# Kernel optimization log

Measured on AMD Instinct MI355X. Metric: run time of the kernel, lower is better.

## Reference

```python
"""Hybrid parallel-head-group backbone block (DEPTH layers) for a flow-matching generator over latent tokens.

Inputs:  x (BATCH, SEQ, D_MODEL) noisy latent tokens on a grid of width GRID_W (row = t // GRID_W, col = t % GRID_W);
         c (BATCH, D_MODEL) conditioning vector; ctx (BATCH, CTX_LEN, D_MODEL) un-noised context prefix tokens;
         c_ctx (D_MODEL,) learned modulation vector used for the context tokens; per-layer weights stacked on a
         leading DEPTH axis.
Output:  latent stream (BATCH, SEQ, D_MODEL) after the final RMSNorm.

Each layer: adaLN-modulated RMSNorm -> one combined input projection whose columns are partitioned among four
parallel head groups (bidirectional gated DeltaNet | windowed GQA with sink | chunked spatial-gating MLP |
bidirectional mLSTM) -> concatenation over head groups -> one output projection -> gated residual; then an
adaLN-modulated squared-ReLU MLP with gated residual. Context and latent tokens share all weights.
"""
import math
import jax
import jax.numpy as jnp
from jax import lax

D_MODEL = 1024
BATCH = 8
SEQ = 2048
DEPTH = 4

CTX_LEN = 256
GRID_W = 64
HEAD_DIM = 64
D_MIX = D_MODEL
GROUP_W = D_MIX // 4
N_GROUP_HEADS = GROUP_W // HEAD_DIM
N_DIR = 2
NORM_EPS = 1e-6
N_MOD = 6
GDN_HEADS = N_GROUP_HEADS
GDN_CONV = 5
GDN_CHUNK = 64
SWA_Q_HEADS = N_GROUP_HEADS
SWA_KV_HEADS = 2
SWA_WINDOW = 128
SWA_BLOCK = 128
ROPE_THETA = 10000.0
GMLP_GROUPS = N_GROUP_HEADS
GMLP_CHUNK = 128
MLSTM_HEADS = N_GROUP_HEADS
MLSTM_CHUNK = 64
D_FF = 4 * D_MODEL

IN_SPLITS = (GROUP_W, GROUP_W, GROUP_W, GROUP_W, N_DIR * GDN_HEADS, N_DIR * GDN_HEADS,
             GROUP_W, SWA_KV_HEADS * HEAD_DIM, SWA_KV_HEADS * HEAD_DIM,
             GROUP_W, GROUP_W,
             GROUP_W, GROUP_W, GROUP_W, GROUP_W, N_DIR * MLSTM_HEADS, N_DIR * MLSTM_HEADS)
D_IN = sum(IN_SPLITS)


def rmsnorm(x, w):
    xf = x.astype(jnp.float32)
    y = xf * lax.rsqrt(jnp.mean(xf * xf, axis=-1, keepdims=True) + NORM_EPS)
    return (y * w.astype(jnp.float32)).astype(x.dtype)


def l2norm(x):
    xf = x.astype(jnp.float32)
    return xf * lax.rsqrt(jnp.sum(xf * xf, axis=-1, keepdims=True) + NORM_EPS)


def heads(t, n):
    return t.reshape(t.shape[:-1] + (n, t.shape[-1] // n))


def split_cols(z):
    out, start = [], 0
    for size in IN_SPLITS:
        out.append(z[..., start:start + size])
        start += size
    return out


def modulate(h, shift, scale):
    return h * (1 + scale) + shift


def dwconv_centred(x, w):
    k, ch = w.shape
    return lax.conv_general_dilated(x, w[:, None, :].astype(x.dtype), window_strides=(1,),
                                    padding=[(k // 2, k // 2)], dimension_numbers=('NWC', 'WIO', 'NWC'),
                                    feature_group_count=ch)


def to_chunks(t, chunk):
    bsz, length, h = t.shape[:3]
    t = t.astype(jnp.float32).reshape((bsz, length // chunk, chunk, h) + t.shape[3:])
    return jnp.moveaxis(t, (1, 3), (0, 2))


def from_chunks(t):
    t = jnp.moveaxis(t, (0, 2), (1, 3))
    return t.reshape((t.shape[0], t.shape[1] * t.shape[2]) + t.shape[3:])


def gdn_scan(q, k, v, g, beta, state):
    '''Chunked gated delta rule. q,k (B,L,H,dk) l2-normalised, v (B,L,H,dv), g log-decay (B,L,H),
    beta (B,L,H), state (B,H,dk,dv): S_t = a_t (I - b_t k_t k_t^T) S_{t-1} + b_t k_t v_t^T, o_t = S_t^T q_t.'''
    dk, dv = q.shape[-1], v.shape[-1]
    q = to_chunks(q, GDN_CHUNK) * dk ** -0.5
    k = to_chunks(k, GDN_CHUNK)
    v = to_chunks(v, GDN_CHUNK)
    g = to_chunks(g, GDN_CHUNK)
    beta = to_chunks(beta, GDN_CHUNK)
    idx = jnp.arange(GDN_CHUNK)
    incl = idx[:, None] >= idx[None, :]
    strict = idx[:, None] > idx[None, :]
    gcum = jnp.cumsum(g, axis=-1)
    decay = jnp.exp(jnp.where(incl, gcum[..., :, None] - gcum[..., None, :], -jnp.inf))
    kbeta = k * beta[..., None]
    a = jnp.where(strict, jnp.einsum('nbhik,nbhjk->nbhij', kbeta, k) * decay, 0.0)
    rhs = jnp.concatenate([v * beta[..., None], kbeta * jnp.exp(gcum)[..., None]], axis=-1)
    sol = lax.linalg.triangular_solve(a + jnp.eye(GDN_CHUNK, dtype=jnp.float32), rhs,
                                      left_side=True, lower=True)
    u, w = sol[..., :dv], sol[..., dv:]
    attn = jnp.einsum('nbhik,nbhjk->nbhij', q, k) * decay
    q_dec = q * jnp.exp(gcum)[..., None]
    k_dec = k * jnp.exp(gcum[..., -1:] - gcum)[..., None]
    g_last = jnp.exp(gcum[..., -1])

    def step(s, inp):
        u_c, w_c, attn_c, q_c, k_c, gl_c = inp
        v_new = u_c - jnp.einsum('bhck,bhkv->bhcv', w_c, s)
        o = jnp.einsum('bhck,bhkv->bhcv', q_c, s) + jnp.einsum('bhij,bhjv->bhiv', attn_c, v_new)
        s = s * gl_c[..., None, None] + jnp.einsum('bhck,bhcv->bhkv', k_c, v_new)
        return s, o

    state, o = lax.scan(step, state, (u, w, attn, q_dec, k_dec, g_last))
    return from_chunks(o), state


def mlstm_scan(q, k, v, ig, fg, state):
    '''Chunkwise-parallel stabilised mLSTM. q,k (B,L,H,dk), v (B,L,H,dv), ig/fg gate pre-activations (B,L,H),
    state = (C (B,H,dk,dv), n (B,H,dk), m (B,H)); h_t = (C_t q_t) / max(|n_t.q_t|, 1) in stabilised units.'''
    dk = q.shape[-1]
    q = to_chunks(q, MLSTM_CHUNK) * dk ** -0.5
    k = to_chunks(k, MLSTM_CHUNK)
    v = to_chunks(v, MLSTM_CHUNK)
    ig = to_chunks(ig, MLSTM_CHUNK)
    logf = jax.nn.log_sigmoid(to_chunks(fg, MLSTM_CHUNK))
    idx = jnp.arange(MLSTM_CHUNK)
    incl = idx[:, None] >= idx[None, :]
    b = jnp.cumsum(logf, axis=-1)
    dmat = jnp.where(incl, b[..., :, None] - b[..., None, :] + ig[..., None, :], -jnp.inf)
    dmax = jnp.max(dmat, axis=-1)
    qk = jnp.einsum('nbhik,nbhjk->nbhij', q, k)
    b_last = b[..., -1]
    w_state = b[..., -1:] - b + ig
    w_state_max = jnp.max(w_state, axis=-1)

    def step(carry, inp):
        c_mem, n_vec, m = carry
        q_c, k_c, v_c, b_c, d_c, dmax_c, qk_c, ws_c, wsmax_c, bl_c = inp
        inter = b_c + m[..., None]
        m_t = jnp.maximum(inter, dmax_c)
        s = qk_c * jnp.exp(d_c - m_t[..., None])
        w_inter = jnp.exp(inter - m_t)
        num = (w_inter[..., None] * jnp.einsum('bhck,bhkv->bhcv', q_c, c_mem)
               + jnp.einsum('bhij,bhjv->bhiv', s, v_c))
        den = w_inter * jnp.einsum('bhck,bhk->bhc', q_c, n_vec) + jnp.sum(s, axis=-1)
        h = num / jnp.maximum(jnp.abs(den), jnp.exp(-m_t))[..., None]
        m_new = jnp.maximum(bl_c + m, wsmax_c)
        carry_decay = jnp.exp(bl_c + m - m_new)
        k_w = k_c * jnp.exp(ws_c - m_new[..., None])[..., None]
        c_mem = carry_decay[..., None, None] * c_mem + jnp.einsum('bhck,bhcv->bhkv', k_w, v_c)
        n_vec = carry_decay[..., None] * n_vec + jnp.sum(k_w, axis=-2)
        return (c_mem, n_vec, m_new), h

    state, h = lax.scan(step, state, (q, k, v, b, dmat, dmax, qk, w_state, w_state_max, b_last))
    return from_chunks(h), state


def bidirectional_prefixed(scan_fn, ctx_seq, ctx_gates, lat_seq, lat_gates, state0):
    '''Per direction: scan the context from state0, then scan the latent tokens from that direction's final
    context state. Gate tensors are (B, L, N_DIR, H); direction d uses slice d. Outputs summed over directions.'''
    out_x, out_c = 0.0, 0.0
    for d in range(N_DIR):
        flip = (lambda t: jnp.flip(t, axis=1)) if d == 1 else (lambda t: t)
        c_args = [flip(t) for t in ctx_seq] + [flip(gt[:, :, d]) for gt in ctx_gates]
        x_args = [flip(t) for t in lat_seq] + [flip(gt[:, :, d]) for gt in lat_gates]
        o_c, ctx_state = scan_fn(*c_args, state0)
        o_x, _ = scan_fn(*x_args, ctx_state)
        out_c = out_c + flip(o_c)
        out_x = out_x + flip(o_x)
    return out_x, out_c


def gdn_mixer(lat, cx, conv_w, a_log, dt_bias, norm_w):
    dtype = lat[0].dtype

    def branch(q, k, v, a, b):
        qkv = jax.nn.silu(dwconv_centred(jnp.concatenate([q, k, v], axis=-1), conv_w))
        q, k, v = jnp.split(qkv, 3, axis=-1)
        g = -jnp.exp(a_log.astype(jnp.float32)) * jax.nn.softplus(
            heads(a.astype(jnp.float32), N_DIR) + dt_bias.astype(jnp.float32))
        beta = jax.nn.sigmoid(heads(b.astype(jnp.float32), N_DIR))
        seq = (l2norm(heads(q, GDN_HEADS)), l2norm(heads(k, GDN_HEADS)), heads(v, GDN_HEADS))
        return seq, (g, beta)

    (sx, gx), (sc, gcx) = branch(*lat[:3], *lat[4:]), branch(*cx[:3], *cx[4:])
    state0 = jnp.zeros((lat[0].shape[0], GDN_HEADS, HEAD_DIM, HEAD_DIM), jnp.float32)
    ox, oc = bidirectional_prefixed(gdn_scan, sc, gcx, sx, gx, state0)

    def finish(o, z):
        o = rmsnorm(o, norm_w) * jax.nn.silu(heads(z.astype(jnp.float32), GDN_HEADS))
        return o.reshape(o.shape[:2] + (GROUP_W,)).astype(dtype)

    return finish(ox, lat[3]), finish(oc, cx[3])


def axial_rope(length, dtype):
    rows = length // GRID_W
    row = jnp.repeat(jnp.arange(rows), GRID_W).astype(jnp.float32)
    col = (jnp.arange(rows * GRID_W) % GRID_W).astype(jnp.float32)
    n_freq = HEAD_DIM // 4
    inv = jnp.power(ROPE_THETA, -jnp.arange(n_freq, dtype=jnp.float32) / n_freq)
    ang = jnp.concatenate([row[:, None] * inv, col[:, None] * inv], axis=-1)
    return jnp.cos(ang)[:, None, :].astype(dtype), jnp.sin(ang)[:, None, :].astype(dtype)


def apply_rope(t, cos, sin):
    half = t.shape[-1] // 2
    t1, t2 = t[..., :half], t[..., half:]
    return jnp.concatenate([t1 * cos - t2 * sin, t1 * sin + t2 * cos], axis=-1)


def sink_softmax(sink_logit, scores):
    sk = jnp.broadcast_to(sink_logit, scores.shape[:-1] + (1,))
    return jax.nn.softmax(jnp.concatenate([sk, scores], axis=-1), axis=-1)[..., 1:]


def banded_window_attention(q, k, v, kc, vc, sink):
    bsz, length, hq, dh = q.shape
    hkv = k.shape[2]
    grp = hq // hkv
    blk = SWA_BLOCK
    nb = length // blk
    scale = dh ** -0.5
    qb = q.reshape(bsz, nb, blk, hkv, grp, dh)

    def band(t):
        tp = jnp.pad(t, ((0, 0), (blk, blk), (0, 0), (0, 0))).reshape(bsz, nb + 2, blk, hkv, dh)
        return jnp.concatenate([tp[:, :-2], tp[:, 1:-1], tp[:, 2:]], axis=2)

    kb, vb = band(k), band(v)
    s_loc = jnp.einsum('bnqhgd,bnkhd->bnhgqk', qb, kb).astype(jnp.float32) * scale
    s_ctx = jnp.einsum('bnqhgd,bchd->bnhgqc', qb, kc).astype(jnp.float32) * scale
    qi = jnp.arange(blk)[:, None]
    kj = jnp.arange(3 * blk)[None, :]
    kpos = jnp.arange(nb)[:, None, None] * blk + kj[None] - blk
    mask = (jnp.abs(kj - blk - qi) <= SWA_WINDOW)[None] & (kpos >= 0) & (kpos < length)
    s_loc = jnp.where(mask[None, :, None, None], s_loc, -jnp.inf)
    sk = sink.astype(jnp.float32).reshape(hkv, grp)[None, None, :, :, None, None]
    p = sink_softmax(sk, jnp.concatenate([s_loc, s_ctx], axis=-1)).astype(v.dtype)
    p_loc, p_ctx = p[..., :3 * blk], p[..., 3 * blk:]
    o = (jnp.einsum('bnhgqk,bnkhd->bnqhgd', p_loc, vb)
         + jnp.einsum('bnhgqc,bchd->bnqhgd', p_ctx, vc))
    return o.reshape(bsz, length, hq * dh)


def context_attention(qc, kc, vc, sink):
    bsz, lc, hq, dh = qc.shape
    hkv = kc.shape[2]
    grp = hq // hkv
    q = qc.reshape(bsz, lc, hkv, grp, dh)
    s = jnp.einsum('bqhgd,bkhd->bhgqk', q, kc).astype(jnp.float32) * dh ** -0.5
    sk = sink.astype(jnp.float32).reshape(hkv, grp)[None, :, :, None, None]
    p = sink_softmax(sk, s).astype(vc.dtype)
    return jnp.einsum('bhgqk,bkhd->bqhgd', p, vc).reshape(bsz, lc, hq * dh)


def swa_mixer(lat, cx, sink):
    qx, kx, vx = lat
    qc, kc, vc = cx
    cos, sin = axial_rope(qx.shape[1], qx.dtype)
    qx = apply_rope(heads(qx, SWA_Q_HEADS), cos, sin)
    kx = apply_rope(heads(kx, SWA_KV_HEADS), cos, sin)
    kc, vc = heads(kc, SWA_KV_HEADS), heads(vc, SWA_KV_HEADS)
    o_x = banded_window_attention(qx, kx, heads(vx, SWA_KV_HEADS), kc, vc, sink)
    o_c = context_attention(heads(qc, SWA_Q_HEADS), kc, vc, sink)
    return o_x, o_c


def gmlp_mixer(u, v, w_s, b_s, norm_w):
    bsz, length, _ = u.shape
    n = length // GMLP_CHUNK
    u = jax.nn.gelu(u)
    v = rmsnorm(jax.nn.gelu(v), norm_w)
    vb = v.reshape(bsz, n, GMLP_CHUNK, GMLP_GROUPS, GROUP_W // GMLP_GROUPS)
    mixed = jnp.einsum('gpq,bnqgd->bnpgd', w_s, vb) + b_s.T[None, None, :, :, None]
    return u * mixed.reshape(bsz, length, GROUP_W)


def mlstm_mixer(lat, cx, ig_bias, fg_bias, norm_w):
    dtype = lat[0].dtype

    def branch(q, k, v, i, f):
        seq = (heads(q, MLSTM_HEADS), heads(k, MLSTM_HEADS), heads(v, MLSTM_HEADS))
        gates = (heads(i.astype(jnp.float32), N_DIR) + ig_bias.astype(jnp.float32),
                 heads(f.astype(jnp.float32), N_DIR) + fg_bias.astype(jnp.float32))
        return seq, gates

    (sx, gx), (sc, gcx) = branch(*lat[:3], *lat[4:]), branch(*cx[:3], *cx[4:])
    bsz = lat[0].shape[0]
    state0 = (jnp.zeros((bsz, MLSTM_HEADS, HEAD_DIM, HEAD_DIM), jnp.float32),
              jnp.zeros((bsz, MLSTM_HEADS, HEAD_DIM), jnp.float32),
              jnp.zeros((bsz, MLSTM_HEADS), jnp.float32))
    hx, hc = bidirectional_prefixed(mlstm_scan, sc, gcx, sx, gx, state0)

    def finish(h, o):
        h = rmsnorm(h, norm_w.reshape(MLSTM_HEADS, HEAD_DIM)).reshape(h.shape[:2] + (GROUP_W,))
        return (jax.nn.sigmoid(o.astype(jnp.float32)) * h).astype(dtype)

    return finish(hx, lat[3]), finish(hc, cx[3])


def token_mixing(hx, hc, w_in, gdn_conv_w, gdn_a_log, gdn_dt_bias, gdn_norm_w, swa_sink,
                 gmlp_w_s, gmlp_b_s, gmlp_norm_w, mlstm_ig_bias, mlstm_fg_bias, mlstm_norm_w):
    zx = split_cols(hx @ w_in)
    zc = split_cols(hc @ w_in)
    a_x, a_c = gdn_mixer(zx[0:6], zc[0:6], gdn_conv_w, gdn_a_log, gdn_dt_bias, gdn_norm_w)
    b_x, b_c = swa_mixer(zx[6:9], zc[6:9], swa_sink)
    c_x = gmlp_mixer(zx[9], zx[10], gmlp_w_s, gmlp_b_s, gmlp_norm_w)
    c_c = gmlp_mixer(zc[9], zc[10], gmlp_w_s, gmlp_b_s, gmlp_norm_w)
    d_x, d_c = mlstm_mixer(zx[11:17], zc[11:17], mlstm_ig_bias, mlstm_fg_bias, mlstm_norm_w)
    mix_x = jnp.concatenate([a_x, b_x, c_x, d_x], axis=-1)
    mix_c = jnp.concatenate([a_c, b_c, c_c, d_c], axis=-1)
    return mix_x, mix_c


def channel_mlp(h, w1, w2):
    return jnp.square(jax.nn.relu(h @ w1)) @ w2


def setup_inputs(seed: int = 0) -> dict:
    key = jax.random.key(seed)
    ks = iter(jax.random.split(key, 32))
    f32 = jnp.float32

    def nrm(shape, s):
        return jax.random.normal(next(ks), shape, f32) * s

    x = nrm((BATCH, SEQ, D_MODEL), 1.0)
    c = nrm((BATCH, D_MODEL), 1.0)
    ctx = nrm((BATCH, CTX_LEN, D_MODEL), 1.0)
    c_ctx = nrm((D_MODEL,), 1.0)
    ada_w = nrm((DEPTH, D_MODEL, N_MOD * D_MODEL), 0.5 * D_MODEL ** -0.5)
    ada_b = nrm((DEPTH, N_MOD * D_MODEL), 0.02)
    norm1_w = 1.0 + nrm((DEPTH, D_MODEL), 0.02)
    norm2_w = 1.0 + nrm((DEPTH, D_MODEL), 0.02)
    w_in = nrm((DEPTH, D_MODEL, D_IN), D_MODEL ** -0.5)
    w_out = nrm((DEPTH, D_MIX, D_MODEL), D_MIX ** -0.5)
    gdn_conv_w = nrm((DEPTH, GDN_CONV, 3 * GROUP_W), GDN_CONV ** -0.5)
    gdn_a_log = jnp.log(jax.random.uniform(next(ks), (DEPTH, N_DIR, GDN_HEADS), f32, 1.0, 16.0))
    dt = jnp.exp(jax.random.uniform(next(ks), (DEPTH, N_DIR, GDN_HEADS), f32,
                                    math.log(1e-3), math.log(1e-1)))
    gdn_dt_bias = dt + jnp.log(-jnp.expm1(-dt))
    gdn_norm_w = 1.0 + nrm((DEPTH, HEAD_DIM), 0.02)
    swa_sink = nrm((DEPTH, SWA_Q_HEADS), 1.0)
    gmlp_w_s = nrm((DEPTH, GMLP_GROUPS, GMLP_CHUNK, GMLP_CHUNK), GMLP_CHUNK ** -0.5)
    gmlp_b_s = 1.0 + nrm((DEPTH, GMLP_GROUPS, GMLP_CHUNK), 0.02)
    gmlp_norm_w = 1.0 + nrm((DEPTH, GROUP_W), 0.02)
    mlstm_ig_bias = nrm((DEPTH, N_DIR, MLSTM_HEADS), 0.1)
    mlstm_fg_bias = 3.0 + 3.0 * jax.random.uniform(next(ks), (DEPTH, N_DIR, MLSTM_HEADS), f32)
    mlstm_norm_w = 1.0 + nrm((DEPTH, GROUP_W), 0.02)
    mlp_w1 = nrm((DEPTH, D_MODEL, D_FF), D_MODEL ** -0.5)
    mlp_w2 = nrm((DEPTH, D_FF, D_MODEL), D_FF ** -0.5)
    final_norm_w = 1.0 + nrm((D_MODEL,), 0.02)
    return {'x': x, 'c': c, 'ctx': ctx, 'c_ctx': c_ctx, 'ada_w': ada_w, 'ada_b': ada_b,
            'norm1_w': norm1_w, 'norm2_w': norm2_w, 'w_in': w_in, 'w_out': w_out,
            'gdn_conv_w': gdn_conv_w, 'gdn_a_log': gdn_a_log, 'gdn_dt_bias': gdn_dt_bias,
            'gdn_norm_w': gdn_norm_w, 'swa_sink': swa_sink, 'gmlp_w_s': gmlp_w_s, 'gmlp_b_s': gmlp_b_s,
            'gmlp_norm_w': gmlp_norm_w, 'mlstm_ig_bias': mlstm_ig_bias, 'mlstm_fg_bias': mlstm_fg_bias,
            'mlstm_norm_w': mlstm_norm_w, 'mlp_w1': mlp_w1, 'mlp_w2': mlp_w2, 'final_norm_w': final_norm_w}


def reference(x, c, ctx, c_ctx, ada_w, ada_b, norm1_w, norm2_w, w_in, w_out, gdn_conv_w, gdn_a_log,
              gdn_dt_bias, gdn_norm_w, swa_sink, gmlp_w_s, gmlp_b_s, gmlp_norm_w, mlstm_ig_bias,
              mlstm_fg_bias, mlstm_norm_w, mlp_w1, mlp_w2, final_norm_w):
    for l in range(DEPTH):
        last = l == DEPTH - 1
        mod_x = jnp.split((jax.nn.silu(c) @ ada_w[l] + ada_b[l])[:, None, :], N_MOD, axis=-1)
        mod_c = jnp.split((jax.nn.silu(c_ctx) @ ada_w[l] + ada_b[l])[None, None, :], N_MOD, axis=-1)
        hx = modulate(rmsnorm(x, norm1_w[l]), mod_x[0], mod_x[1])
        hc = modulate(rmsnorm(ctx, norm1_w[l]), mod_c[0], mod_c[1])
        mix_x, mix_c = token_mixing(hx, hc, w_in[l], gdn_conv_w[l], gdn_a_log[l], gdn_dt_bias[l],
                                    gdn_norm_w[l], swa_sink[l], gmlp_w_s[l], gmlp_b_s[l], gmlp_norm_w[l],
                                    mlstm_ig_bias[l], mlstm_fg_bias[l], mlstm_norm_w[l])
        x = x + mod_x[2] * (mix_x @ w_out[l])
        x = x + mod_x[5] * channel_mlp(modulate(rmsnorm(x, norm2_w[l]), mod_x[3], mod_x[4]),
                                       mlp_w1[l], mlp_w2[l])
        if not last:
            ctx = ctx + mod_c[2] * (mix_c @ w_out[l])
            ctx = ctx + mod_c[5] * channel_mlp(modulate(rmsnorm(ctx, norm2_w[l]), mod_c[3], mod_c[4]),
                                               mlp_w1[l], mlp_w2[l])
    return rmsnorm(x, final_norm_w)
```

## Files before the change

kernel.hip:

```cpp
#include <hip/hip_runtime.h>
#include <cstdio>
#include <cstdint>
#ifndef MK_PER_PHASE
#define MK_PER_PHASE 0
#endif
#define PROBE_KIND -1
#define PROBE_SUB 0
namespace pg8 {
#define PG8_LAS __attribute__((address_space(3)))
typedef unsigned short bf16_t;
typedef short bf16x8 __attribute__((ext_vector_type(8)));
typedef float f32x4 __attribute__((ext_vector_type(4)));
typedef unsigned u32x4 __attribute__((ext_vector_type(4)));
constexpr int BM = 256, BK = 64, HALF = 128, HTB = HALF * BK * 2  , STAGE_BYTES = 8 * HTB, NXCD = 8, WGM = 8;

__host__ __device__ __forceinline__ int lds_byte(int r, int c) { const int st = (r >> 4) * 2 + (c >> 5), rr = r & 15, cc = c & 31, ob = rr * 64 + cc * 2; return st * 1024 + (ob ^ (((ob >> 9) & 1) << 5)); }
__host__ __device__ __forceinline__ void stage_rc(int b, int& R, int& C) { const int st = b / 1024, sb = b % 1024, swz = sb ^ (((sb >> 9) & 1) << 5); R = (st >> 1) * 16 + swz / 64; C = (st & 1) * 32 + (swz % 64) / 2; }
__host__ __device__ __forceinline__ int perm32(int rho) { const int n = rho >> 4, i = rho & 15; return 8 * (i >> 2) + 4 * n + (i & 3); }

struct Unit { int pm, pn, kofs, nt, slab; };
struct Gemm { const bf16_t* A; const bf16_t* Bt; int M, N, K, lda, ldb; };

struct StaticOrder {
    int nM, nN, nwg, G, c, ntk, nsp, nsplit, kslice, pm0;
    __host__ __device__ void init(int M, int N, int K, int G_, int c_) { nM = M / BM; nN = N / BM; nwg = nM * nN; G = G_; c = c_; ntk = K / BK; nsp = 0; nsplit = 1; kslice = K; pm0 = nM; }
    __host__ __device__ void add_split(int npanels, int nsplit_, int K) { nsplit = nsplit_; kslice = K / nsplit_; nsp = npanels * nN * nsplit_; }
    __host__ __device__ void map(long L, Unit& u) const {
        int wgid = (int)L; { const int q = nwg / NXCD, r = nwg % NXCD, xcd = wgid % NXCD, off = wgid / NXCD; wgid = (xcd < r ? xcd * (q + 1) : r * (q + 1) + (xcd - r) * q) + off; }
        const int nig = WGM * nN, gid = wgid / nig, fm = gid * WGM, gsz = (nM - fm) < WGM ? (nM - fm) : WGM;
        u.pm = fm + ((wgid % nig) % gsz); u.pn = (wgid % nig) / gsz; u.kofs = 0; u.nt = ntk; u.slab = 0;
    }
    __host__ __device__ bool next(int i, Unit& u) const {
        const long L = (long)i * G + c;
        if (L < nwg) { map(L, u); return true; }
        const long J = L - nwg; if (J >= nsp) return false;
        const int ks = (int)(J % nsplit), tile = (int)(J / nsplit);
        u.pn = tile % nN; u.pm = pm0 + tile / nN; u.kofs = ks * kslice; u.nt = kslice / BK; u.slab = ks + 1; return true;
    }
    __device__ __forceinline__ void a_ready(const Unit&) const {}
    __device__ __forceinline__ void done(const Unit&) const {}
};

__device__ __forceinline__ unsigned cvt_pk_bf16(float lo, float hi) { unsigned r; asm volatile("v_cvt_pk_bf16_f32 %0, %1, %2" : "=v"(r) : "v"(lo), "v"(hi)); return r; }

template <int ACT  > struct EpiBf16 {
    static constexpr bool PERM = true, AFTER_DRAIN = false;
    bf16_t* O; int ldc;
    __device__ __forceinline__ void operator()(const f32x4 (&acc)[2][2][4][2], const Unit& u, int wr, int wc, int fr, int fq) const {
        const int row0 = u.pm * BM + wr * 64 + fr; const int col0 = u.pn * BM + wc * 32 + 8 * fq;
#pragma unroll
        for (int ai = 0; ai < 2; ++ai)
#pragma unroll
            for (int m = 0; m < 4; ++m) { bf16_t* rowp = O + (size_t)(row0 + ai * HALF + m * 16) * ldc + col0;
#pragma unroll
                for (int bj = 0; bj < 2; ++bj) { f32x4 v0 = acc[ai][bj][m][0], v1 = acc[ai][bj][m][1];
                    if (ACT == 1) {
#pragma unroll
                        for (int e = 0; e < 4; ++e) { float a = fmaxf(v0[e], 0.f), b = fmaxf(v1[e], 0.f); v0[e] = a * a; v1[e] = b * b; } }
                    u32x4 w; w.x = cvt_pk_bf16(v0[0], v0[1]); w.y = cvt_pk_bf16(v0[2], v0[3]); w.z = cvt_pk_bf16(v1[0], v1[1]); w.w = cvt_pk_bf16(v1[2], v1[3]);
                    *(u32x4*)(rowp + bj * HALF) = w; } }
    }
};

struct EpiResid {
    static constexpr bool PERM = false, AFTER_DRAIN = false;
    float* xlat; float* xctx; const float* gmod; float* slab;
    __device__ __forceinline__ void operator()(const f32x4 (&acc)[2][2][4][2], const Unit& u, int wr, int wc, int fr, int fq) const {
        if (u.slab) {
            float* sb = slab + (size_t)(u.slab - 1) * 2048 * 1024 + (size_t)(u.pm - 64) * BM * 1024 + u.pn * BM + wc * 32 + 4 * fq;
#pragma unroll
            for (int ai = 0; ai < 2; ++ai)
#pragma unroll
                for (int m = 0; m < 4; ++m) { float* rowp = sb + (size_t)(ai * HALF + wr * 64 + m * 16 + fr) * 1024;
#pragma unroll
                    for (int bj = 0; bj < 2; ++bj)
#pragma unroll
                        for (int n = 0; n < 2; ++n) *(f32x4*)(rowp + bj * HALF + n * 16) = acc[ai][bj][m][n]; }
            return;
        }
        const int bm = u.pm < 64 ? (u.pm >> 3) : 8;
        float* base = u.pm < 64 ? xlat + (size_t)u.pm * BM * 1024 : xctx + (size_t)(u.pm - 64) * BM * 1024;
        const float* g = gmod + bm * 6144;
        const int col0 = u.pn * BM + wc * 32 + 4 * fq;
        f32x4 gv[2][2];
#pragma unroll
        for (int bj = 0; bj < 2; ++bj)
#pragma unroll
            for (int n = 0; n < 2; ++n) gv[bj][n] = *(const f32x4*)(g + col0 + bj * HALF + n * 16);
#pragma unroll
        for (int ai = 0; ai < 2; ++ai)
#pragma unroll
            for (int m = 0; m < 4; ++m) { float* rowp = base + (size_t)(ai * HALF + wr * 64 + m * 16 + fr) * 1024 + col0;
                f32x4 xv[2][2];
#pragma unroll
                for (int bj = 0; bj < 2; ++bj)
#pragma unroll
                    for (int n = 0; n < 2; ++n) xv[bj][n] = *(const f32x4*)(rowp + bj * HALF + n * 16);
#pragma unroll
                for (int bj = 0; bj < 2; ++bj)
#pragma unroll
                    for (int n = 0; n < 2; ++n) *(f32x4*)(rowp + bj * HALF + n * 16) = xv[bj][n] + gv[bj][n] * acc[ai][bj][m][n];
                if (m & 1) asm volatile("" ::: "memory"); }
    }
};

template <class Epi, class Sched, bool ALIGN_EPI = false, bool SP2 = false>
__device__ __forceinline__ void gemm_phase(PG8_LAS unsigned char* lds, const Gemm g, const Sched& S, const Epi& E, int tid_in) {
    int tid_o = tid_in; asm volatile("" : "+v"(tid_o)); const int tid = tid_o, wid = __builtin_amdgcn_readfirstlane(tid >> 6), lane = tid & 63, wr = wid >> 2, wc = wid & 3, fr = lane & 15, fq = lane >> 4;
    const int lda = g.lda, ldb = g.ldb;
    unsigned voffA[2], voffB[2];
#pragma unroll
    for (int i = 0; i < 2; ++i) { int R, C; stage_rc(tid * 16 + i * 8192, R, C); const int Rb = Epi::PERM ? ((R & ~31) + perm32(R & 31)) : R;
        voffA[i] = (unsigned)(R * lda + C) * 2u; voffB[i] = (unsigned)(Rb * ldb + C) * 2u; }
    const size_t kstep = (size_t)(BK * 2);
    const size_t hstepA = (size_t)HALF * lda * 2, hstepB = (size_t)HALF * ldb * 2;
    const size_t tstepA = 2 * hstepA, tstepB = 2 * hstepB;
    const unsigned ldsw = (unsigned)wid * 1024u;
    const int aoff = lds_byte(wr * 64 + fr, fq * 8), boff = lds_byte(wc * 32 + fr, fq * 8);
#define PG8_SA(b, h) (((b) * 2 + (h)) * HTB)
#define PG8_SB(b, h) ((4 + (b) * 2 + (h)) * HTB)
#define PG8_STAGE(bufoff, gbase, voff) do { _Pragma("unroll") for (int _i = 0; _i < 2; ++_i) \
        __builtin_amdgcn_global_load_lds((const unsigned*)((const char*)(gbase) + (voff)[_i]), (PG8_LAS unsigned*)(lds + (bufoff) + ldsw + _i * 8192), 16, 0, 0); } while (0)
#define PG8_LDA(dst, b, h) do { _Pragma("unroll") for (int m = 0; m < 4; ++m) _Pragma("unroll") for (int k = 0; k < 2; ++k) dst[m][k] = *(const PG8_LAS bf16x8*)(lds + PG8_SA(b, h) + aoff + m * 2048 + k * 1024); } while (0)
#define PG8_LDB(dst, b, h) do { _Pragma("unroll") for (int n = 0; n < 2; ++n) _Pragma("unroll") for (int k = 0; k < 2; ++k) dst[n][k] = *(const PG8_LAS bf16x8*)(lds + PG8_SB(b, h) + boff + n * 2048 + k * 1024); } while (0)
#define PG8_MMA(ai, bj, At, Bt) do { __builtin_amdgcn_s_setprio(1); _Pragma("unroll") for (int m = 0; m < 4; ++m) _Pragma("unroll") for (int n = 0; n < 2; ++n) _Pragma("unroll") for (int k = 0; k < 2; ++k) \
        acc[ai][bj][m][n] = __builtin_amdgcn_mfma_f32_16x16x32_bf16(Bt[n][k], At[m][k], acc[ai][bj][m][n], 0, 0, 0); __builtin_amdgcn_s_setprio(0); } while (0)
#define PG8_WAIT_V(n) asm volatile("s_waitcnt vmcnt(" #n ")" ::: "memory")
#define PG8_WAIT_L(n) asm volatile("s_waitcnt lgkmcnt(" #n ")" ::: "memory")
#define PG8_BAR __builtin_amdgcn_s_barrier()
#define PG8_SCHED __builtin_amdgcn_sched_barrier(0)
    Unit cur, nxt; int ui = 0;
    if (!S.next(0, cur)) return;
    f32x4 acc[2][2][4][2];
#pragma unroll
    for (int a = 0; a < 2; ++a)
#pragma unroll
        for (int b = 0; b < 2; ++b)
#pragma unroll
            for (int m = 0; m < 4; ++m)
#pragma unroll
                for (int n = 0; n < 2; ++n) acc[a][b][m][n] = (f32x4){0.f, 0.f, 0.f, 0.f};
    bf16x8 At[4][2], B0[2][2], B1[2][2];
    const char* cA = (const char*)g.A + (size_t)cur.pm * tstepA + (size_t)cur.kofs * 2; const char* cB = (const char*)g.Bt + (size_t)cur.pn * tstepB + (size_t)cur.kofs * 2;
    S.a_ready(cur);
    if constexpr (SP2) {
        PG8_STAGE(PG8_SB(0, 0), cB, voffB); PG8_STAGE(PG8_SB(0, 1), cB + hstepB, voffB); PG8_STAGE(PG8_SA(0, 0), cA, voffA); PG8_STAGE(PG8_SA(0, 1), cA + hstepA, voffA);
        if (wr == 1) PG8_BAR;
        PG8_WAIT_V(2); PG8_BAR;
        PG8_STAGE(PG8_SB(1, 0), cB + kstep, voffB); PG8_STAGE(PG8_SA(1, 0), cA + kstep, voffA); PG8_STAGE(PG8_SB(1, 1), cB + hstepB + kstep, voffB);
        PG8_WAIT_V(6); PG8_BAR;
    } else {
        PG8_STAGE(PG8_SB(0, 0), cB, voffB); PG8_STAGE(PG8_SA(0, 0), cA, voffA); PG8_STAGE(PG8_SB(0, 1), cB + hstepB, voffB); PG8_STAGE(PG8_SA(0, 1), cA + hstepA, voffA);
        if (wr == 1) PG8_BAR;
        PG8_WAIT_V(4); PG8_BAR;
        PG8_STAGE(PG8_SB(1, 0), cB + kstep, voffB); PG8_STAGE(PG8_SA(1, 0), cA + kstep, voffA); PG8_STAGE(PG8_SB(1, 1), cB + hstepB + kstep, voffB);
        PG8_WAIT_V(6); PG8_BAR;
    }
    for (;;) {
        const bool has_next = S.next(ui + 1, nxt);
        const char* nA = has_next ? (const char*)g.A + (size_t)nxt.pm * tstepA + (size_t)nxt.kofs * 2 : cA; const char* nB = has_next ? (const char*)g.Bt + (size_t)nxt.pn * tstepB + (size_t)nxt.kofs * 2 : cB;
        const int nt = cur.nt;
        for (int t = 0; t < nt; t += 2) {
            const bool last = (t == nt - 2);
            const char* a1 = cA + (size_t)(t + 1) * kstep;
            const char* a2 = last ? nA : cA + (size_t)(t + 2) * kstep; const char* b2 = last ? nB : cB + (size_t)(t + 2) * kstep;
            const char* a3 = a2 + kstep; const char* b3 = b2 + kstep;
            if (last && has_next) S.a_ready(nxt);
            if constexpr (SP2) {
            PG8_LDB(B0, 0, 0); PG8_LDB(B1, 0, 1); PG8_SCHED; PG8_LDA(At, 0, 0); PG8_STAGE(PG8_SA(1, 1), a1 + hstepA, voffA);
            PG8_WAIT_V(8); PG8_WAIT_L(0); PG8_BAR; PG8_MMA(0, 0, At, B0); PG8_MMA(0, 1, At, B1); PG8_BAR; PG8_SCHED;
            PG8_LDA(At, 0, 1); PG8_STAGE(PG8_SB(0, 0), b2, voffB); PG8_STAGE(PG8_SB(0, 1), b2 + hstepB, voffB); PG8_STAGE(PG8_SA(0, 0), a2, voffA);
            PG8_WAIT_V(8); PG8_WAIT_L(0); PG8_BAR; PG8_MMA(1, 0, At, B0); PG8_MMA(1, 1, At, B1); PG8_BAR; PG8_SCHED;
            PG8_LDB(B0, 1, 0); PG8_LDB(B1, 1, 1); PG8_SCHED; PG8_LDA(At, 1, 0); PG8_STAGE(PG8_SA(0, 1), a2 + hstepA, voffA);
            PG8_WAIT_V(8); PG8_WAIT_L(0); PG8_BAR; PG8_MMA(0, 0, At, B0); PG8_MMA(0, 1, At, B1); PG8_BAR; PG8_SCHED;
            PG8_LDA(At, 1, 1); PG8_STAGE(PG8_SB(1, 0), b3, voffB); PG8_STAGE(PG8_SB(1, 1), b3 + hstepB, voffB); PG8_STAGE(PG8_SA(1, 0), a3, voffA);
            PG8_WAIT_V(8); PG8_WAIT_L(0); PG8_BAR; PG8_MMA(1, 0, At, B0); PG8_MMA(1, 1, At, B1); PG8_BAR; PG8_SCHED;
            } else {
            PG8_LDB(B0, 0, 0); PG8_SCHED; PG8_LDA(At, 0, 0); PG8_STAGE(PG8_SA(1, 1), a1 + hstepA, voffA);
            PG8_WAIT_L(8); PG8_BAR; PG8_WAIT_L(0); PG8_MMA(0, 0, At, B0); PG8_BAR; PG8_SCHED;
            PG8_LDB(B1, 0, 1); PG8_STAGE(PG8_SB(0, 0), b2, voffB);
            PG8_BAR; PG8_WAIT_L(0); PG8_MMA(0, 1, At, B1); PG8_BAR;
            PG8_LDA(At, 0, 1); PG8_STAGE(PG8_SA(0, 0), a2, voffA);
            PG8_BAR; PG8_WAIT_L(0); PG8_MMA(1, 0, At, B0); PG8_BAR; PG8_SCHED;
            PG8_STAGE(PG8_SB(0, 1), b2 + hstepB, voffB);
            PG8_WAIT_V(6); PG8_BAR; PG8_MMA(1, 1, At, B1); PG8_BAR;
            PG8_LDB(B0, 1, 0); PG8_SCHED; PG8_LDA(At, 1, 0); PG8_STAGE(PG8_SA(0, 1), a2 + hstepA, voffA);
            PG8_WAIT_L(8); PG8_BAR; PG8_WAIT_L(0); PG8_MMA(0, 0, At, B0); PG8_BAR; PG8_SCHED;
            PG8_LDB(B1, 1, 1); PG8_STAGE(PG8_SB(1, 0), b3, voffB);
            PG8_BAR; PG8_WAIT_L(0); PG8_MMA(0, 1, At, B1); PG8_BAR;
            PG8_LDA(At, 1, 1); PG8_STAGE(PG8_SA(1, 0), a3, voffA);
            PG8_BAR; PG8_WAIT_L(0); PG8_MMA(1, 0, At, B0); PG8_BAR; PG8_SCHED;
            PG8_STAGE(PG8_SB(1, 1), b3 + hstepB, voffB);
            PG8_WAIT_V(6); PG8_BAR; PG8_MMA(1, 1, At, B1); PG8_BAR;
            }
        }
        if constexpr (ALIGN_EPI) { if (wr == 0) PG8_BAR; }
        if constexpr (!Epi::AFTER_DRAIN) { E(acc, cur, wr, wc, fr, fq); S.done(cur); }
        if (!has_next) break;
#pragma unroll
        for (int a = 0; a < 2; ++a)
#pragma unroll
            for (int b = 0; b < 2; ++b)
#pragma unroll
                for (int m = 0; m < 4; ++m)
#pragma unroll
                    for (int n = 0; n < 2; ++n) acc[a][b][m][n] = (f32x4){0.f, 0.f, 0.f, 0.f};
        cur = nxt; cA = nA; cB = nB; ++ui;
        if constexpr (ALIGN_EPI) { if (wr == 1) PG8_BAR; }
    }
    PG8_WAIT_V(0);
    if constexpr (!ALIGN_EPI) { if (wr == 0) PG8_BAR; }
    PG8_BAR;
    if constexpr (Epi::AFTER_DRAIN) { E.fused(acc, cur, wr, wc, fr, fq, lds, wid, lane); S.done(cur); }
#undef PG8_SA
#undef PG8_SB
#undef PG8_STAGE
#undef PG8_LDA
#undef PG8_LDB
#undef PG8_MMA
#undef PG8_WAIT_V
#undef PG8_WAIT_L
#undef PG8_BAR
#undef PG8_SCHED
}
}
constexpr int NWAVES = 8;
constexpr int NB = 8, SEQ = 2048, CTXL = 256, D = 1024, DEPTH = 4, FF = 4096;
constexpr int MLAT = NB * SEQ, MCTX = NB * CTXL, MALL = MLAT + MCTX;
constexpr int ZW = 3328;
constexpr int ZC_GQ = 0, ZC_GK = 256, ZC_GV = 512, ZC_GZ = 768, ZC_SQ = 1024, ZC_SK = 1280, ZC_SV = 1408, ZC_MU = 1536, ZC_MV = 1792,
              ZC_LQ = 2048, ZC_LK = 2304, ZC_LV = 2560, ZC_LO = 2816, ZC_GA = 3072, ZC_GB = 3080, ZC_LI = 3088, ZC_LF = 3096;
constexpr float EPS = 1e-6f;
constexpr size_t MiB = 1u << 20;
constexpr size_t WS_CTL = 0, CTL_ZERO_BYTES = 65536;
constexpr size_t WS_MOD = 1 * MiB;
constexpr size_t WS_WIN = 2 * MiB, WS_WOUT = 9 * MiB, WS_W1 = 11 * MiB, WS_W2 = 19 * MiB, WS_WSP = 27 * MiB;
constexpr size_t WS_CHS = 27 * MiB + 512 * 1024;
constexpr size_t WS_GLG = 27 * MiB + 768 * 1024;
constexpr size_t WS_XC = 29 * MiB;
constexpr size_t WS_H = 37 * MiB;
constexpr size_t WS_MIX = 73 * MiB;
constexpr size_t WS_Z = 109 * MiB;
constexpr size_t WS_PG = 226 * MiB;
constexpr size_t WS_PM = 298 * MiB;
constexpr size_t WS_HID = 109 * MiB;
constexpr size_t WS_SLAB = 254 * MiB;
constexpr size_t WS_END = 343 * MiB;
constexpr int NSPLIT_OUT = 4, NSPLIT_2 = 8;
constexpr int CW_BAR = 1024;
constexpr int LDS_BYTES = 147456;
constexpr int MISC_OFF = 131072 + 8192;

#define LAS __attribute__((address_space(3)))
typedef unsigned short bf16_t;
typedef unsigned v4u __attribute__((ext_vector_type(4)));
typedef unsigned v2u __attribute__((ext_vector_type(2)));
typedef float f32x4 __attribute__((ext_vector_type(4)));
typedef short bf16x8 __attribute__((ext_vector_type(8)));
#define LDS_WAIT() asm volatile("s_waitcnt lgkmcnt(0)" ::: "memory")
#define VM_WAIT() asm volatile("s_waitcnt vmcnt(0)" ::: "memory")
__device__ __forceinline__ unsigned f2bf(float f) { unsigned u = __builtin_bit_cast(unsigned, f); return (u + 0x7fffu + ((u >> 16) & 1u)) >> 16; }
__device__ __forceinline__ unsigned pk2(float lo, float hi) { return f2bf(lo) | (f2bf(hi) << 16); }
__device__ __forceinline__ float bf2f(unsigned v) { return __builtin_bit_cast(float, v << 16); }
__device__ __forceinline__ float bflo(unsigned w) { return __builtin_bit_cast(float, w << 16); }
__device__ __forceinline__ float bfhi(unsigned w) { return __builtin_bit_cast(float, w & 0xffff0000u); }
__device__ __forceinline__ float wave_sum(float v) {
#pragma unroll
    for (int o = 1; o < 64; o <<= 1) v += __shfl_xor(v, o);
    return v;
}
__device__ __forceinline__ float frcp(float x) { return __builtin_amdgcn_rcpf(x); }
__device__ __forceinline__ float frsq(float x) { return __builtin_amdgcn_rsqf(x); }
__device__ __forceinline__ float fexp(float x) { return __builtin_amdgcn_exp2f(x * 1.4426950408889634f); }
__device__ __forceinline__ float flog1p(float y) { return y < 0.02f ? y * (1.0f - y * (0.5f - y * (0.33333333f - 0.25f * y))) : __builtin_amdgcn_logf(1.0f + y) * 0.6931471805599453f; }
__device__ __forceinline__ float sigmoidf_(float x) { return frcp(1.f + fexp(-x)); }
__device__ __forceinline__ float siluf_(float x) { return x * frcp(1.f + fexp(-x)); }
__device__ __forceinline__ float softplusf_(float x) { return x > 20.f ? x : flog1p(fexp(x)); }
__device__ __forceinline__ float logsigf_(float x) { return x >= 0.f ? -flog1p(fexp(-x)) : x - flog1p(fexp(x)); }
__device__ __forceinline__ float geluf_(float x) { const float u = 0.7978845608028654f * (x + 0.044715f * x * x * x); const float th = 1.0f - 2.0f * frcp(1.0f + fexp(2.0f * u)); return 0.5f * x * (1.f + th); }
template <int KS> __device__ __forceinline__ f32x4 mma_ll(const LAS bf16_t* A, int lda, const LAS bf16_t* Bt, int ldb, f32x4 acc, int lane) {
    const LAS bf16_t* ap = A + (lane & 15) * lda + 8 * (lane >> 4);
    const LAS bf16_t* bp = Bt + (lane & 15) * ldb + 8 * (lane >> 4);
#pragma unroll
    for (int ks = 0; ks < KS; ++ks) {
        const bf16x8 a = *(const LAS bf16x8*)(ap + 32 * ks); const bf16x8 b = *(const LAS bf16x8*)(bp + 32 * ks);
        acc = __builtin_amdgcn_mfma_f32_16x16x32_bf16(a, b, acc, 0, 0, 0);
    }
    return acc;
}
__device__ __forceinline__ v2u pack4(const f32x4 v) { v2u r; r.x = pk2(v[0], v[1]); r.y = pk2(v[2], v[3]); return r; }
__device__ __forceinline__ f32x4 unpack4(const v2u w) { f32x4 r; r[0] = bflo(w.x); r[1] = bfhi(w.x); r[2] = bflo(w.y); r[3] = bfhi(w.y); return r; }
__device__ __forceinline__ int chunk_row0(int b, int cidx) { return cidx < 4 ? MLAT + b * CTXL + cidx * 64 : b * SEQ + (cidx - 4) * 64; }

#define XB_TMO      128
#define XB_XCNT(j)  (256  + 64 * (j))
#define XB_XSUB(j)  (1280 + 64 * (j))
#define XB_XGEN(j)  (2304 + 64 * (j))
#define XB_TOP      3328
#define XB_TOPGEN   3392
#define XCD_BAR_WORDS 3456
#define XB_SPIN_CAP (1u << 18)

__device__ __forceinline__ unsigned xb_ld(unsigned* p)              { return __hip_atomic_load(p, __ATOMIC_RELAXED, __HIP_MEMORY_SCOPE_AGENT); }
__device__ __forceinline__ unsigned xb_add(unsigned* p, unsigned v) { return __hip_atomic_fetch_add(p, v, __ATOMIC_RELAXED, __HIP_MEMORY_SCOPE_AGENT); }
__device__ __forceinline__ unsigned xb_xcc_id() { return (unsigned)__builtin_amdgcn_s_getreg((3 << 11) | 20) & 0xFu; }
#define XB_SPIN(cond, bar) do { unsigned _sp = 0; while (cond) { __builtin_amdgcn_s_sleep(1); \
    if ((++_sp & 255u) == 0u) { if (xb_ld(&(bar)[XB_TMO])) break; if (_sp > XB_SPIN_CAP) { atomicAdd(&(bar)[XB_TMO], 1u); break; } } } } while (0)

struct XcdBarrier {
    unsigned* bar; unsigned x;
    volatile LAS unsigned* st;
};

__device__ __forceinline__ XcdBarrier xcd_barrier_post(unsigned* bar, volatile LAS unsigned* st, int tid) {
    XcdBarrier b; b.bar = bar; b.x = xb_xcc_id(); b.st = st;
    if (tid == 0) (void)xb_add(&bar[XB_XCNT(b.x)], 1u);
    return b;
}
__device__ __forceinline__ void xcd_barrier_complete(unsigned* bar, unsigned x, unsigned& nloc, unsigned& nx) {
    const unsigned G = gridDim.x * gridDim.y * gridDim.z;
    unsigned sum, cnt, mine, sp = 0u;
    for (;;) {
        sum = 0u; cnt = 0u; mine = 0u;
#pragma unroll
        for (unsigned j = 0; j < 16; ++j) { const unsigned c = xb_ld(&bar[XB_XCNT(j)]); sum += c; cnt += (c > 0u) ? 1u : 0u; mine = (j == x) ? c : mine; }
        if (sum == G) break;
        __builtin_amdgcn_s_sleep(1);
        if ((++sp & 255u) == 0u) { if (xb_ld(&bar[XB_TMO])) break; if (sp > XB_SPIN_CAP) { atomicAdd(&bar[XB_TMO], 1u); break; } }
    }
    nloc = mine > 0u ? mine : 1u; nx = cnt > 0u ? cnt : 1u;
}

__device__ __forceinline__ void xcd_barrier(const XcdBarrier& b, int tid) {
    asm volatile("s_waitcnt vmcnt(0)" ::: "memory");
    __syncthreads();
    if (tid == 0) {
        unsigned* bar = b.bar;
        __builtin_amdgcn_s_waitcnt(0);
        unsigned nloc = b.st[0], nx = b.st[1];
        if (nloc == 0u) { xcd_barrier_complete(bar, b.x, nloc, nx); b.st[0] = nloc; b.st[1] = nx; }
        const unsigned old = xb_add(&bar[XB_XSUB(b.x)], 1u);
        const unsigned gen = old / nloc;
        if (old + 1u == (gen + 1u) * nloc) {
            __builtin_amdgcn_fence(__ATOMIC_RELEASE, "agent");
            asm volatile("s_waitcnt vmcnt(0)" ::: "memory");
            const unsigned og = xb_add(&bar[XB_TOP], 1u);
            const unsigned tg = og / nx;
            if (og + 1u == (tg + 1u) * nx) xb_add(&bar[XB_TOPGEN], 1u);
            else XB_SPIN(xb_ld(&bar[XB_TOPGEN]) == tg, bar);
            __builtin_amdgcn_fence(__ATOMIC_ACQUIRE, "agent");
            xb_add(&bar[XB_XGEN(b.x)], 1u);
            asm volatile("s_waitcnt vmcnt(0)" ::: "memory");
        } else {
            XB_SPIN(xb_ld(&bar[XB_XGEN(b.x)]) == gen, bar);
            __builtin_amdgcn_fence(__ATOMIC_ACQUIRE, "agent");
            asm volatile("s_waitcnt vmcnt(0)" ::: "memory");
        }
    }
    __syncthreads();
}

struct Frame {
    LAS unsigned char* lds;
    int wave, G, gw, NGW;
    const float *x, *c, *ctx, *cctx, *ada_w, *ada_b, *norm1_w, *norm2_w, *w_in, *w_out, *conv_w, *a_log, *dt_bias, *gdn_norm_w, *sink, *w_s, *b_s,
                *gmlp_norm_w, *ig_bias, *fg_bias, *mlstm_norm_w, *w1, *w2, *final_w;
    float* out; unsigned char* ws;
    float *MOD, *XC, *CHS, *GLG, *GLM, *WI, *PEND, *SLAB;
    bf16_t *WIN, *WOUT, *W1, *W2, *WSP, *H, *MIX, *Z, *PG, *PM, *HID;
};

__device__ __forceinline__ int fresh_lane() { int t; asm volatile("v_mbcnt_lo_u32_b32 %0, -1, 0\n\tv_mbcnt_hi_u32_b32 %0, -1, %0" : "=v"(t)); return t; }
__device__ __forceinline__ void phase_mod(const Frame& F) {
    LAS float* sact = (LAS float*)F.lds;
    const int lane0 = fresh_lane(), tid0 = F.wave * 64 + lane0;
    for (int i = tid0; i < 9 * 1024; i += NWAVES * 64) { const float v = i < 8192 ? F.c[i] : F.cctx[i - 8192]; sact[i] = v * frcp(1.f + fexp(-v)); }
    __syncthreads();
    for (int task = F.gw; task < DEPTH * 384; task += F.NGW) {
        const int lane = fresh_lane();
        const int l = task / 384, cg = task % 384, col = cg * 16 + (lane & 15), kq = lane >> 4;
        const float* w = F.ada_w + (size_t)l * 1024 * 6144 + col;
        float acc[9];
#pragma unroll
        for (int b = 0; b < 9; ++b) acc[b] = 0.f;
#pragma unroll 4
        for (int k = kq; k < 1024; k += 4) { const float wv = w[(size_t)k * 6144];
#pragma unroll
            for (int b = 0; b < 9; ++b) acc[b] += sact[b * 1024 + k] * wv; }
#pragma unroll
        for (int b = 0; b < 9; ++b) { acc[b] += __shfl_xor(acc[b], 16); acc[b] += __shfl_xor(acc[b], 32); }
        if (kq == 0) { const float bias = F.ada_b[l * 6144 + col];
#pragma unroll
            for (int b = 0; b < 9; ++b) F.MOD[(l * 9 + b) * 6144 + col] = acc[b] + bias; }
    }
    __syncthreads();
}

__device__ __forceinline__ void transpose_item(const float* W, int K, int N, int Ndst, bf16_t* WT, LAS float* scr, int item, int lane, bool remap) {
    const int nblk = Ndst / 32, kb = item / nblk, nb = item % nblk, k0 = 64 * kb, n0 = 32 * nb;
    const int n = n0 + (lane & 31);
    const int src = remap ? (n < 1024 ? n : n < 3072 ? n + 16 : n < 3088 ? n - 2048 : n < 3104 ? n : -1) : n;
#pragma unroll 8
    for (int i = 0; i < 32; ++i) { const int kk = 2 * i + (lane >> 5); scr[kk * 33 + (lane & 31)] = src >= 0 ? W[(size_t)(k0 + kk) * N + src] : 0.f; }
    LDS_WAIT(); asm volatile("" ::: "memory");
    const int c = lane & 7;
#pragma unroll
    for (int j = 0; j < 4; ++j) { const int nn = (lane >> 3) + 8 * j; const LAS float* s = scr + (8 * c) * 33 + nn;
        v4u o; o.x = pk2(s[0 * 33], s[1 * 33]); o.y = pk2(s[2 * 33], s[3 * 33]); o.z = pk2(s[4 * 33], s[5 * 33]); o.w = pk2(s[6 * 33], s[7 * 33]);
        *(v4u*)(WT + (size_t)(n0 + nn) * K + k0 + 8 * c) = o; }
    LDS_WAIT(); asm volatile("" ::: "memory");
}
__device__ __forceinline__ void convert_weights(const Frame& F, int l) {
    LAS float* scr = (LAS float*)(F.lds + F.wave * 16384);
    constexpr int I_IN = 16 * (ZW / 32), I_OUT = 16 * 32, I_1 = 16 * 128, I_2 = 64 * 32, I_S = 128;
    for (int it = F.gw; it < I_IN + I_OUT + I_1 + I_2 + I_S; it += F.NGW) {
        int r = it; const int lane = fresh_lane();
        if (r < I_IN) { transpose_item(F.w_in + (size_t)l * 1024 * 3104, 1024, 3104, ZW, F.WIN, scr, r, lane, true); continue; } r -= I_IN;
        if (r < I_OUT) { transpose_item(F.w_out + (size_t)l * 1024 * 1024, 1024, 1024, 1024, F.WOUT, scr, r, lane, false); continue; } r -= I_OUT;
        if (r < I_1) { transpose_item(F.w1 + (size_t)l * 1024 * 4096, 1024, 4096, 4096, F.W1, scr, r, lane, false); continue; } r -= I_1;
        if (r < I_2) { transpose_item(F.w2 + (size_t)l * 4096 * 1024, 4096, 1024, 1024, F.W2, scr, r, lane, false); continue; } r -= I_2;
        { const float* s = F.w_s + (size_t)l * 65536 + r * 512 + lane * 8; const f32x4 a = *(const f32x4*)s, b = *(const f32x4*)(s + 4);
          v4u o; o.x = pk2(a[0], a[1]); o.y = pk2(a[2], a[3]); o.z = pk2(b[0], b[1]); o.w = pk2(b[2], b[3]); *(v4u*)(F.WSP + r * 512 + lane * 8) = o; }
    }
}

__device__ __forceinline__ void phase_norm(const Frame& F, int l, int which, int nrows, int nslab, const float* sgate) {
    const float* nwp = (which == 0 ? F.norm1_w : F.norm2_w) + l * 1024;
    const bool init = (which == 0 && l == 0);
    for (int m = F.gw; m < nrows; m += F.NGW) {
        const int lane = fresh_lane();
        const bool lat = m < MLAT; const int bm = lat ? (m >> 11) : 8;
        float* xrow = lat ? F.out + (size_t)m * 1024 : F.XC + (size_t)(m - MLAT) * 1024;
        const float* src = init ? (lat ? F.x + (size_t)m * 1024 : F.ctx + (size_t)(m - MLAT) * 1024) : xrow;
        const float* mod = F.MOD + (l * 9 + bm) * 6144 + (which == 0 ? 0 : 3 * 1024);
        f32x4 v[4]; float s = 0.f;
#pragma unroll
        for (int j = 0; j < 4; ++j) v[j] = *(const f32x4*)(src + 256 * j + 4 * lane);
        const bool red = !lat && nslab > 0;
        if (red) {
#pragma unroll
            for (int j = 0; j < 4; ++j) { f32x4 a = {0.f, 0.f, 0.f, 0.f};
                for (int k = 0; k < nslab; ++k) a += *(const f32x4*)(F.SLAB + ((size_t)k * MCTX + (m - MLAT)) * 1024 + 256 * j + 4 * lane);
                v[j] += a * *(const f32x4*)(sgate + 256 * j + 4 * lane); }
        }
#pragma unroll
        for (int j = 0; j < 4; ++j) s += (v[j][0] * v[j][0] + v[j][1] * v[j][1]) + (v[j][2] * v[j][2] + v[j][3] * v[j][3]);
        const float rstd = frsq(wave_sum(s) * (1.f / 1024.f) + EPS);
#pragma unroll
        for (int j = 0; j < 4; ++j) {
            const int col = 256 * j + 4 * lane;
            if (init || red) *(f32x4*)(xrow + col) = v[j];
            const f32x4 nw = *(const f32x4*)(nwp + col), sh = *(const f32x4*)(mod + col), sc = *(const f32x4*)(mod + 1024 + col);
            const f32x4 hh = (v[j] * rstd * nw) * (sc + 1.0f) + sh;
            *(v2u*)(F.H + (size_t)m * 1024 + col) = pack4(hh);
        }
    }
}
__device__ __forceinline__ void phase_final(const Frame& F, bool poison) {
    for (int m = F.gw; m < MLAT; m += F.NGW) {
        const int lane = fresh_lane();
        float* xrow = F.out + (size_t)m * 1024;
        f32x4 v[4]; float s = 0.f;
#pragma unroll
        for (int j = 0; j < 4; ++j) { v[j] = *(const f32x4*)(xrow + 256 * j + 4 * lane); s += (v[j][0] * v[j][0] + v[j][1] * v[j][1]) + (v[j][2] * v[j][2] + v[j][3] * v[j][3]); }
        float rstd = frsq(wave_sum(s) * (1.f / 1024.f) + EPS);
        if (poison) rstd = __builtin_nanf("");
#pragma unroll
        for (int j = 0; j < 4; ++j) { const int col = 256 * j + 4 * lane; const f32x4 nw = *(const f32x4*)(F.final_w + col); *(f32x4*)(xrow + col) = v[j] * rstd * nw; }
    }
}

__device__ __forceinline__ void ew_unit(const Frame& F, int l, int rg) {
    const int r0 = rg * 16;
    const int t_o = F.wave * 64 + fresh_lane();
    const int tid = t_o, lane_ = t_o & 63, wave_ = __builtin_amdgcn_readfirstlane(t_o >> 6);
#pragma unroll 1
    for (int j = 0; j < 6; ++j) {
        const int idx = tid + 512 * j, rr = idx / 192, pr = idx % 192, hd = pr >> 5, f = pr & 31, row = r0 + rr;
        const int col = (hd < 4 ? ZC_SQ + hd * 64 : ZC_SK + (hd - 4) * 64) + f;
        bf16_t* p = F.Z + (size_t)row * ZW + col;
        if (row < MLAT) {
            const int t = row & (SEQ - 1); const float pos = (float)(f < 16 ? (t >> 6) : (t & 63));
            const float inv = __builtin_amdgcn_exp2f(-(float)(f & 15) * 0.8304820237218406f);
            const float ang = pos * inv; const float rev = ang * 0.15915494309189535f; const float cs = __builtin_amdgcn_cosf(rev), sn = __builtin_amdgcn_sinf(rev);
            const float t1 = bf2f(p[0]), t2 = bf2f(p[32]); const float sc = hd < 4 ? 0.125f : 1.0f;
            p[0] = (bf16_t)f2bf((t1 * cs - t2 * sn) * sc); p[32] = (bf16_t)f2bf((t1 * sn + t2 * cs) * sc);
        } else if (hd < 4) {
            p[0] = (bf16_t)f2bf(bf2f(p[0]) * 0.125f); p[32] = (bf16_t)f2bf(bf2f(p[32]) * 0.125f);
        }
    }
#pragma unroll 1
    for (int j = 0; j < 2; ++j) {
        const int row = r0 + 2 * wave_ + j;
        bf16_t* pu = F.Z + (size_t)row * ZW + ZC_MU + 4 * lane_; bf16_t* pv = F.Z + (size_t)row * ZW + ZC_MV + 4 * lane_;
        f32x4 u = unpack4(*(const v2u*)pu), v = unpack4(*(const v2u*)pv); float ss = 0.f;
#pragma unroll
        for (int e = 0; e < 4; ++e) { u[e] = geluf_(u[e]); v[e] = geluf_(v[e]); ss += v[e] * v[e]; }
        const float rs = frsq(wave_sum(ss) * (1.f / 256.f) + EPS);
        const f32x4 nw = *(const f32x4*)(F.gmlp_norm_w + l * 256 + 4 * lane_);
        *(v2u*)pu = pack4(u); *(v2u*)pv = pack4(v * rs * nw);
    }
}
__device__ __forceinline__ void chs_unit(const Frame& F, int l, int ck) {
    const int b = ck / 36, cidx = ck % 36, row0 = chunk_row0(b, cidx);
    const int t = F.wave * 64 + fresh_lane();
    LAS float* G = (LAS float*)F.lds;
#pragma unroll
    for (int j = 0; j < 2; ++j) { const int idx = t + 512 * j, p = idx >> 4, c = idx & 15, dh = c & 7;
        const float raw = bf2f(F.Z[(size_t)(row0 + p) * ZW + ZC_LI + c]);
        G[c * 64 + p] = c < 8 ? raw + F.ig_bias[l * 8 + dh] : logsigf_(raw + F.fg_bias[l * 8 + dh]); }
    __syncthreads();
    if (t < 8) { const int d = t >> 2, h = t & 3; float bsum = 0.f, mx = -1e30f;
        for (int i = 0; i < 64; ++i) { const int p = d ? 63 - i : i; bsum += G[(8 + t) * 64 + p]; mx = fmaxf(mx, G[t * 64 + p] - bsum); }
        float* o = F.CHS + ((((b * 4 + h) * 2 + d) * 36) + cidx) * 2; o[0] = bsum; o[1] = bsum + mx; }
    __syncthreads();
}

__device__ __forceinline__ void gdn_prep_unit(const Frame& F, int l, int u) {
    const int b = u / 144, h = (u / 36) & 3, cidx = u % 36;
    const int row0 = chunk_row0(b, cidx);
    const int seg_lo = cidx < 4 ? MLAT + b * CTXL : b * SEQ, seg_hi = seg_lo + (cidx < 4 ? CTXL : SEQ);
    const int t_o = F.wave * 64 + fresh_lane();
    const int t = t_o, lane = t & 63, w = __builtin_amdgcn_readfirstlane(t >> 6), lr = lane & 15, lq = lane >> 4;
    LAS unsigned char* L = F.lds;
    LAS bf16_t* Qs = (LAS bf16_t*)(L + 0); LAS bf16_t* Ks = (LAS bf16_t*)(L + 9216); LAS bf16_t* Kt = (LAS bf16_t*)(L + 18432); LAS bf16_t* Vt = (LAS bf16_t*)(L + 27648);
    LAS float* gS = (LAS float*)(L + 36864); LAS float* bS = gS + 128; LAS float* gcS = gS + 256; LAS float* totS = gS + 384;
    LAS float* As = (LAS float*)(L + 38912);
    LAS float* CV = (LAS float*)(L + 38912);
    LAS bf16_t* UT = (LAS bf16_t*)(L + 38912); LAS bf16_t* UTd = UT + 4608; LAS bf16_t* WT = UT + 9216; LAS bf16_t* WTd = UT + 13824;
    LAS bf16_t* Tb = (LAS bf16_t*)(L + 75776);
    LAS bf16_t* At = (LAS bf16_t*)(L + 112640);
    if (t < 384) {
        const int pair = t % 96, rg = t / 96, c0 = 2 * pair, part = c0 >> 6, d0 = c0 & 63, zcol = part * 256 + h * 64 + d0;
        float cw[5][2];
#pragma unroll
        for (int j = 0; j < 5; ++j) { const float* wp = F.conv_w + (size_t)(l * 5 + j) * 768 + part * 256 + h * 64 + d0; cw[j][0] = wp[0]; cw[j][1] = wp[1]; }
        float win[20][2];
#pragma unroll
        for (int rr = 0; rr < 20; ++rr) { const int row = row0 + rg * 16 - 2 + rr; unsigned wv = 0u;
            if (row >= seg_lo && row < seg_hi) wv = *(const unsigned*)(F.Z + (size_t)row * ZW + zcol);
            win[rr][0] = bflo(wv); win[rr][1] = bfhi(wv); }
#pragma unroll
        for (int i = 0; i < 16; ++i) { float a0 = 0.f, a1 = 0.f;
#pragma unroll
            for (int j = 0; j < 5; ++j) { a0 += cw[j][0] * win[i + j][0]; a1 += cw[j][1] * win[i + j][1]; }
            CV[(rg * 16 + i) * 196 + c0] = siluf_(a0); CV[(rg * 16 + i) * 196 + c0 + 1] = siluf_(a1); }
    } else {
        const int tt = t - 384, d = tt >> 6, p = tt & 63; const bf16_t* zr = F.Z + (size_t)(row0 + p) * ZW;
        const float a = bf2f(zr[ZC_GA + d * 4 + h]), bb = bf2f(zr[ZC_GB + d * 4 + h]);
        gS[d * 64 + p] = -fexp(F.a_log[l * 8 + d * 4 + h]) * softplusf_(a + F.dt_bias[l * 8 + d * 4 + h]);
        bS[d * 64 + p] = sigmoidf_(bb);
    }
    __syncthreads();
    {
        const int combo = t >> 2, sub = t & 3, row = combo & 63, part = combo >> 6;
        float v[16]; float ss = 0.f;
#pragma unroll
        for (int i = 0; i < 16; ++i) { v[i] = CV[row * 196 + part * 64 + sub * 16 + i]; ss += v[i] * v[i]; }
        ss += __shfl_xor(ss, 1); ss += __shfl_xor(ss, 2);
        const float rs = frsq(ss + EPS);
        LAS bf16_t* dst = (part == 0 ? Qs : Ks) + row * 72 + sub * 16;
        v4u o0, o1;
        o0.x = pk2(v[0] * rs, v[1] * rs); o0.y = pk2(v[2] * rs, v[3] * rs); o0.z = pk2(v[4] * rs, v[5] * rs); o0.w = pk2(v[6] * rs, v[7] * rs);
        o1.x = pk2(v[8] * rs, v[9] * rs); o1.y = pk2(v[10] * rs, v[11] * rs); o1.z = pk2(v[12] * rs, v[13] * rs); o1.w = pk2(v[14] * rs, v[15] * rs);
        *(LAS v4u*)dst = o0; *(LAS v4u*)(dst + 8) = o1;
        if (part == 1) {
#pragma unroll
            for (int i = 0; i < 16; ++i) Kt[(sub * 16 + i) * 72 + row] = (bf16_t)f2bf(v[i] * rs);
        }
        const int vrow = t & 63, dg = t >> 6;
#pragma unroll
        for (int i = 0; i < 8; ++i) Vt[(dg * 8 + i) * 72 + vrow] = (bf16_t)f2bf(CV[vrow * 196 + 128 + dg * 8 + i]);
        if (w < 2) { const int d = w, p = d ? 63 - lane : lane; float s = gS[d * 64 + p];
#pragma unroll
            for (int off = 1; off < 64; off <<= 1) { const float y = __shfl_up(s, off); if (lane >= off) s += y; }
            gcS[d * 64 + p] = s; if (lane == 63) totS[d] = s; }
    }
    __syncthreads();
#pragma unroll
    for (int k2 = 0; k2 < 2; ++k2) {
        const int tt = 2 * w + k2, mt = tt >> 2, nt = tt & 3;
        f32x4 accG = {0.f, 0.f, 0.f, 0.f}, accQ = {0.f, 0.f, 0.f, 0.f};
        accG = mma_ll<2>(Ks + mt * 16 * 72, 72, Ks + nt * 16 * 72, 72, accG, lane);
        accQ = mma_ll<2>(Ks + mt * 16 * 72, 72, Qs + nt * 16 * 72, 72, accQ, lane);
        const int n = nt * 16 + lr, m0 = mt * 16 + 4 * lq;
#pragma unroll
        for (int d = 0; d < 2; ++d) {
            const float gcn = gcS[d * 64 + n], bn = bS[d * 64 + n];
            f32x4 av, tv;
#pragma unroll
            for (int i = 0; i < 4; ++i) { const int m = m0 + i; const float gcm = gcS[d * 64 + m];
                const bool strict = d == 0 ? (m < n) : (m > n); const bool incl = d == 0 ? (m <= n) : (m >= n);
                const float e = fexp(incl ? (gcn - gcm) : 0.f);
                av[i] = strict ? bn * accG[i] * e : 0.f; tv[i] = incl ? 0.125f * accQ[i] * e : 0.f; }
            if (d == 0) *(LAS f32x4*)(As + n * 68 + m0) = av;
            else { f32x4 rv; rv[0] = av[3]; rv[1] = av[2]; rv[2] = av[1]; rv[3] = av[0]; *(LAS f32x4*)(As + 4352 + (63 - n) * 68 + 60 - m0) = rv; }
            *(LAS v2u*)(At + d * 4608 + n * 72 + m0) = pack4(tv);
        }
    }
    __syncthreads();
    if (w < 2) {
        const int d = w; const LAS float* Ad = As + d * 4352;
        float tr[64]; int lane_o = lane;
        f32x4 rowv[2][16];
        rowv[1][0] = *(const LAS f32x4*)(Ad + 1 * 68);
#pragma unroll
        for (int i = 0; i < 64; ++i) {
            if (i + 1 < 64) {
#pragma unroll
                for (int j4 = 0; j4 < i + 1; j4 += 4) rowv[(i + 1) & 1][j4 >> 2] = *(const LAS f32x4*)(Ad + (i + 1) * 68 + j4);
            }
            asm volatile("" : "+v"(lane_o) :: "memory");
            float a0 = 0.f, a1 = 0.f, a2 = 0.f, a3 = 0.f;
#pragma unroll
            for (int j4 = 0; j4 < i; j4 += 4) {
                const f32x4 av = rowv[i & 1][j4 >> 2];
                a0 += av[0] * tr[j4];
                if (j4 + 1 < i) a1 += av[1] * tr[j4 + 1];
                if (j4 + 2 < i) a2 += av[2] * tr[j4 + 2];
                if (j4 + 3 < i) a3 += av[3] * tr[j4 + 3];
            }
            tr[i] = (lane_o == i ? 1.f : 0.f) - ((a0 + a1) + (a2 + a3));
        }
        const int pb = d ? 63 - lane : lane; const float sb = bS[d * 64 + pb], sbe = sb * fexp(gcS[d * 64 + pb]);
        LAS bf16_t* T0 = Tb + d * 9216; LAS bf16_t* T1 = T0 + 4608;
#pragma unroll
        for (int i = 0; i < 64; ++i) { const int pa = d ? 63 - i : i; T0[pa * 72 + pb] = (bf16_t)f2bf(tr[i] * sb); T1[pa * 72 + pb] = (bf16_t)f2bf(tr[i] * sbe); }
    }
    __syncthreads();
#pragma unroll 1
    for (int d = 0; d < 2; ++d) {
        const int ud = u * 2 + d; const float tot = totS[d];
        const LAS bf16_t* T0 = Tb + d * 9216; const LAS bf16_t* T1 = T0 + 4608; const LAS bf16_t* Ad = At + d * 4608;
        {
            const bool isw = w >= 4; const LAS bf16_t* Aop = isw ? T1 : T0; const LAS bf16_t* Bop = isw ? Kt : Vt;
            LAS bf16_t* o0 = isw ? WT : UT; LAS bf16_t* o1 = isw ? WTd : UTd;
#pragma unroll
            for (int k4 = 0; k4 < 4; ++k4) { const int tt = (w & 3) * 4 + k4, mt = tt >> 2, nt = tt & 3;
                f32x4 acc = {0.f, 0.f, 0.f, 0.f}; acc = mma_ll<2>(Aop + mt * 16 * 72, 72, Bop + nt * 16 * 72, 72, acc, lane);
                const int n = nt * 16 + lr, m0 = mt * 16 + 4 * lq; f32x4 dv;
#pragma unroll
                for (int i = 0; i < 4; ++i) dv[i] = acc[i] * fexp(tot - gcS[d * 64 + m0 + i]);
                *(LAS v2u*)(o0 + n * 72 + m0) = pack4(acc); *(LAS v2u*)(o1 + n * 72 + m0) = pack4(dv); }
        }
        __syncthreads();
        {
            const int prod = w >> 1; bf16_t* gout = F.PG + (size_t)ud * 16384 + prod * 4096;
            const LAS bf16_t* Aop = prod == 0 ? WTd : prod == 1 ? Kt : prod == 2 ? WT : Ad;
            const LAS bf16_t* Bop = prod == 0 ? Kt : prod == 1 ? UTd : prod == 2 ? Ad : UT;
#pragma unroll
            for (int k8 = 0; k8 < 8; ++k8) { const int tt = (w & 1) * 8 + k8, mt = tt >> 2, nt = tt & 3;
                f32x4 acc = {0.f, 0.f, 0.f, 0.f}; acc = mma_ll<2>(Aop + mt * 16 * 72, 72, Bop + nt * 16 * 72, 72, acc, lane);
                const int n = nt * 16 + lr, m0 = mt * 16 + 4 * lq;
                if (prod == 2) { const f32x4 qv = unpack4(*(const LAS v2u*)(Qs + n * 72 + m0)); const float e = 0.125f * fexp(gcS[d * 64 + n]); acc = qv * e - acc; }
                const int off = (prod == 0 || prod == 2) ? ((nt * 2 + (mt >> 1)) * 64 + ((mt & 1) * 2 + (lq >> 1)) * 16 + lr) * 8 + 4 * (lq & 1) : ((mt * 4 + nt) * 64 + lane) * 4;
                *(v2u*)(gout + off) = pack4(acc); }
        }
        if (t == 0) F.GLG[ud] = fexp(tot);
        __syncthreads();
    }
}

__device__ __forceinline__ void mlstm_prep_unit(const Frame& F, int l, int u) {
    const int b = u / 144, h = (u / 36) & 3, cidx = u % 36;
    const int row0 = chunk_row0(b, cidx);
    const int t_o = F.wave * 64 + fresh_lane();
    const int t = t_o, lane = t & 63, w = __builtin_amdgcn_readfirstlane(t >> 6), lr = lane & 15, lq = lane >> 4;
    LAS unsigned char* L = F.lds;
    LAS bf16_t* Qs = (LAS bf16_t*)(L + 0); LAS bf16_t* Ks = (LAS bf16_t*)(L + 9216); LAS bf16_t* Vta = (LAS bf16_t*)(L + 18432);
    LAS bf16_t* Kte = (LAS bf16_t*)(L + 29952);
    LAS bf16_t* S0 = (LAS bf16_t*)(L + 48384);
    LAS float* igS = (LAS float*)(L + 66816); LAS float* lfS = igS + 128; LAS float* bS = igS + 256; LAS float* dmS = igS + 384; LAS float* rS = igS + 512;
    LAS float* flS = igS + 640; LAS float* eS = igS + 768; LAS float* mpS = igS + 896; LAS float* chS = igS + 904;
    {
        const int r = t >> 3, seg = t & 7; const bf16_t* zr = F.Z + (size_t)(row0 + r) * ZW + h * 64 + seg * 8;
        const v4u q = *(const v4u*)(zr + ZC_LQ), k = *(const v4u*)(zr + ZC_LK), v = *(const v4u*)(zr + ZC_LV);
        *(LAS v4u*)(Qs + r * 72 + seg * 8) = q; *(LAS v4u*)(Ks + r * 72 + seg * 8) = k;
        Vta[(seg * 8 + 0) * 72 + r] = (bf16_t)(v.x & 0xffffu); Vta[(seg * 8 + 1) * 72 + r] = (bf16_t)(v.x >> 16);
        Vta[(seg * 8 + 2) * 72 + r] = (bf16_t)(v.y & 0xffffu); Vta[(seg * 8 + 3) * 72 + r] = (bf16_t)(v.y >> 16);
        Vta[(seg * 8 + 4) * 72 + r] = (bf16_t)(v.z & 0xffffu); Vta[(seg * 8 + 5) * 72 + r] = (bf16_t)(v.z >> 16);
        Vta[(seg * 8 + 6) * 72 + r] = (bf16_t)(v.w & 0xffffu); Vta[(seg * 8 + 7) * 72 + r] = (bf16_t)(v.w >> 16);
#pragma unroll
        for (int j = 0; j < 2; ++j) { const int idx = t + 512 * j, rr = 64 + (idx >> 6), cc = idx & 63; Vta[rr * 72 + cc] = (bf16_t)(rr == 64 ? 0x3F80u : 0u); }
        if (t < 128) { const int d = t >> 6, p = t & 63; const bf16_t* zg = F.Z + (size_t)(row0 + p) * ZW;
            igS[d * 64 + p] = bf2f(zg[ZC_LI + d * 4 + h]) + F.ig_bias[l * 8 + d * 4 + h];
            lfS[d * 64 + p] = logsigf_(bf2f(zg[ZC_LF + d * 4 + h]) + F.fg_bias[l * 8 + d * 4 + h]); }
        if (t >= 128 && t < 272) chS[t - 128] = F.CHS[(size_t)((b * 4 + h) * 2) * 72 + (t - 128)];
    }
    __syncthreads();
    if (w < 2) {
        const int d = w, p = d ? 63 - lane : lane;
        const int step_of = d ? (cidx < 4 ? 3 - cidx : 39 - cidx) : cidx; float mprev = 0.f;
        for (int s = 0; s < step_of; ++s) { const int ci = d ? (s < 4 ? 3 - s : 39 - s) : s; mprev = fmaxf(chS[d * 72 + ci * 2] + mprev, chS[d * 72 + ci * 2 + 1]); }
        const float ig = igS[d * 64 + p]; float bp = lfS[d * 64 + p];
#pragma unroll
        for (int off = 1; off < 64; off <<= 1) { const float y = __shfl_up(bp, off); if (lane >= off) bp += y; }
        float mxp = ig - bp;
#pragma unroll
        for (int off = 1; off < 64; off <<= 1) { const float y = __shfl_up(mxp, off); if (lane >= off) mxp = fmaxf(mxp, y); }
        const float mxall = __shfl(mxp, 63), bl = __shfl(bp, 63);
        const float dmax = bp + mxp, wsmax = bl + mxall;
        const float mnew = fmaxf(bl + mprev, wsmax), cd = fexp(bl + mprev - mnew), e2 = fexp(wsmax - mnew);
        const float mt = fmaxf(bp + mprev, dmax);
        bS[d * 64 + p] = bp; dmS[d * 64 + p] = dmax; rS[d * 64 + p] = fexp(dmax - mt); flS[d * 64 + p] = fexp(-mt);
        eS[d * 64 + p] = fexp(bl - bp + ig - wsmax) * e2;
        const int ud = u * 2 + d; F.WI[ud * 64 + p] = 0.125f * fexp(bp + mprev - mt); if (lane == 0) F.GLM[ud] = cd; }
    __syncthreads();
    {
        const int d = t >> 8, tt = t & 255, p = tt & 63, dg = tt >> 6; const float e = eS[d * 64 + p];
#pragma unroll
        for (int i = 0; i < 16; ++i) Kte[d * 4608 + (dg * 16 + i) * 72 + p] = (bf16_t)f2bf(bf2f(Ks[p * 72 + dg * 16 + i]) * e);
#pragma unroll
        for (int k2 = 0; k2 < 2; ++k2) { const int tl = 2 * w + k2, mt = tl >> 2, nt = tl & 3;
            f32x4 acc = {0.f, 0.f, 0.f, 0.f}; acc = mma_ll<2>(Ks + mt * 16 * 72, 72, Qs + nt * 16 * 72, 72, acc, lane);
            const int n = nt * 16 + lr, m0 = mt * 16 + 4 * lq;
#pragma unroll
            for (int dd = 0; dd < 2; ++dd) { const float bn = bS[dd * 64 + n], dn = dmS[dd * 64 + n], rn = rS[dd * 64 + n]; f32x4 sv;
#pragma unroll
                for (int i = 0; i < 4; ++i) { const int m = m0 + i; const bool incl = dd == 0 ? (m <= n) : (m >= n);
                    const float arg = incl ? (bn - bS[dd * 64 + m] + igS[dd * 64 + m] - dn) : 0.f; sv[i] = incl ? 0.125f * acc[i] * fexp(arg) * rn : 0.f; }
                *(LAS v2u*)(S0 + dd * 4608 + n * 72 + m0) = pack4(sv); } }
    }
    __syncthreads();
    {
        const int d = w >> 2, ud = u * 2 + d; bf16_t* gO = F.PM + (size_t)ud * 10240; bf16_t* gB = gO + 5120;
#pragma unroll 2
        for (int k = 0; k < 10; ++k) { const int tl = (w & 3) * 10 + k; const bool iskv = tl >= 20; const int t2 = iskv ? tl - 20 : tl, mt = t2 / 5, nt = t2 % 5;
            const LAS bf16_t* Aop = (iskv ? Kte : S0) + d * 4608 + mt * 16 * 72;
            f32x4 acc = {0.f, 0.f, 0.f, 0.f}; acc = mma_ll<2>(Aop, 72, Vta + nt * 16 * 72, 72, acc, lane);
            const int n = nt * 16 + lr, m0 = mt * 16 + 4 * lq;
            if (!iskv && n == 65) {
#pragma unroll
                for (int i = 0; i < 4; ++i) acc[i] = flS[d * 64 + m0 + i]; }
            *(v2u*)((iskv ? gB : gO) + ((mt * 5 + nt) * 64 + lane) * 4) = pack4(acc); }
    }
    __syncthreads();
}

template <int NT> struct ScanOps { bf16x8 Qf[2], Mf[2]; v2u bv[NT], ov[NT]; float gl; f32x4 wi; };
template <bool GDN, int NT> __device__ __forceinline__ void scan_load(const Frame& F, int b, int h, int dir, int wq, int lr, int lq, int s, ScanOps<NT>& o) {
    const int cidx = dir ? (s < 4 ? 3 - s : 39 - s) : s;
    const int ud = ((b * 4 + h) * 36 + cidx) * 2 + dir;
    if (GDN) {
        const bf16_t* gM = F.PG + (size_t)ud * 16384; const bf16_t* gQ = gM + 8192;
#pragma unroll
        for (int ks = 0; ks < 2; ++ks) { o.Mf[ks] = *(const bf16x8*)(gM + ((wq * 2 + ks) * 64 + lq * 16 + lr) * 8); o.Qf[ks] = *(const bf16x8*)(gQ + ((wq * 2 + ks) * 64 + lq * 16 + lr) * 8); }
    } else {
        const bf16_t* zq = F.Z + (size_t)(chunk_row0(b, cidx) + 16 * wq + lr) * ZW + ZC_LQ + h * 64;
#pragma unroll
        for (int ks = 0; ks < 2; ++ks) { o.Qf[ks] = *(const bf16x8*)(zq + 32 * ks + 8 * lq); o.Mf[ks] = o.Qf[ks]; }
    }
    const bf16_t* gB = GDN ? F.PG + (size_t)ud * 16384 + 4096 : F.PM + (size_t)ud * 10240 + 5120;
    const bf16_t* gO = GDN ? F.PG + (size_t)ud * 16384 + 12288 : F.PM + (size_t)ud * 10240;
#pragma unroll
    for (int t = 0; t < NT; ++t) { o.bv[t] = *(const v2u*)(gB + ((wq * NT + t) * 64 + lq * 16 + lr) * 4); o.ov[t] = *(const v2u*)(gO + ((wq * NT + t) * 64 + lq * 16 + lr) * 4); }
    o.gl = GDN ? F.GLG[ud] : F.GLM[ud];
    o.wi = (f32x4){1.f, 1.f, 1.f, 1.f}; if (!GDN) o.wi = *(const f32x4*)(F.WI + ud * 64 + 16 * wq + 4 * lq);
}
struct ScanFin { f32x4 pend[4]; unsigned short gz[4][4]; };
template <bool GDN> __device__ __forceinline__ void scan_fin_load(const Frame& F, int b, int h, int dir, int wq, int lr, int lq, int s, const float* PEND, ScanFin& f) {
    const int cidx = dir ? (s < 4 ? 3 - s : 39 - s) : s; const int row0 = chunk_row0(b, cidx);
    const float* pp = PEND + (size_t)((b * 4 + h) * 36 + cidx) * 4096 + (wq * 256 + lq * 16 + lr) * 4;
#pragma unroll
    for (int t = 0; t < 4; ++t) { f.pend[t] = *(const f32x4*)(pp + t * 256);
#pragma unroll
        for (int i = 0; i < 4; ++i) f.gz[t][i] = F.Z[(size_t)(row0 + 16 * wq + 4 * lq + i) * ZW + (GDN ? ZC_GZ : ZC_LO) + h * 64 + 16 * t + lr]; }
}
__device__ __forceinline__ bool scan_first(int s) { return s < 4 ? (s <= 1) : (s <= 19); }
template <bool GDN> __device__ __forceinline__ void scan_finish(const Frame& F, int b, int h, int dir, int wq, int lr, int lq, int s, float* PEND, const f32x4 (&Oin)[4], const ScanFin& f, const float (&nwv)[4]) {
    const int cidx = dir ? (s < 4 ? 3 - s : 39 - s) : s; const int row0 = chunk_row0(b, cidx);
    float* pp = PEND + (size_t)((b * 4 + h) * 36 + cidx) * 4096 + (wq * 256 + lq * 16 + lr) * 4;
    if (scan_first(s)) {
#pragma unroll
        for (int t = 0; t < 4; ++t) *(f32x4*)(pp + t * 256) = Oin[t];
    } else {
        f32x4 O[4]; float ss[4] = {0.f, 0.f, 0.f, 0.f};
#pragma unroll
        for (int t = 0; t < 4; ++t)
#pragma unroll
            for (int i = 0; i < 4; ++i) { O[t][i] = Oin[t][i] + f.pend[t][i]; ss[i] += O[t][i] * O[t][i]; }
#pragma unroll
        for (int i = 0; i < 4; ++i) { ss[i] += __shfl_xor(ss[i], 1); ss[i] += __shfl_xor(ss[i], 2); ss[i] += __shfl_xor(ss[i], 4); ss[i] += __shfl_xor(ss[i], 8); ss[i] = frsq(ss[i] * (1.f / 64.f) + EPS); }
#pragma unroll
        for (int t = 0; t < 4; ++t) { const int dv = 16 * t + lr;
#pragma unroll
            for (int i = 0; i < 4; ++i) { const int row = row0 + 16 * wq + 4 * lq + i;
                const float g = bf2f(f.gz[t][i]);
                const float gate = GDN ? siluf_(g) : sigmoidf_(g);
                F.MIX[(size_t)row * 1024 + (GDN ? 0 : 768) + h * 64 + dv] = (bf16_t)f2bf(O[t][i] * ss[i] * nwv[t] * gate); } }
    }
}
template <bool GDN> __device__ __forceinline__ void scan_wg(const Frame& F, int l, int bh) {
    constexpr int NT = GDN ? 4 : 5;
    const int b = bh >> 2, h = bh & 3;
    const int lane = fresh_lane(), dir = F.wave >> 2, wq = F.wave & 3, lr = lane & 15, lq = lane >> 4;
    LAS bf16_t* St = (LAS bf16_t*)F.lds;
    f32x4 S[NT];
#pragma unroll
    for (int t = 0; t < NT; ++t) S[t] = (f32x4){0.f, 0.f, 0.f, 0.f};
    const float* nw = GDN ? F.gdn_norm_w + l * 64 : F.mlstm_norm_w + l * 256 + h * 64;
    float nwv[4];
#pragma unroll
    for (int t = 0; t < 4; ++t) nwv[t] = nw[16 * t + lr];
    float* PEND = F.PEND + (GDN ? (size_t)0 : (size_t)1152 * 4096);
    ScanOps<NT> cur, nxt; ScanFin fcur, fprev;
    f32x4 Oprev[4];
#pragma unroll
    for (int t = 0; t < 4; ++t) { Oprev[t] = (f32x4){0.f, 0.f, 0.f, 0.f}; fcur.pend[t] = (f32x4){0.f, 0.f, 0.f, 0.f}; fprev.pend[t] = (f32x4){0.f, 0.f, 0.f, 0.f};
#pragma unroll
        for (int i = 0; i < 4; ++i) { fcur.gz[t][i] = 0; fprev.gz[t][i] = 0; } }
    scan_load<GDN, NT>(F, b, h, dir, wq, lr, lq, 0, cur);
#pragma unroll 1
    for (int s = 0; s < 37; ++s) {
        LAS bf16_t* Sb = St + ((dir * 2 + (s & 1)) * 80) * 72;
        if (s < 36) {
#pragma unroll
            for (int t = 0; t < NT; ++t) *(LAS v2u*)(Sb + (16 * t + lr) * 72 + 16 * wq + 4 * lq) = pack4(S[t]); }
        VM_WAIT();
        __syncthreads();
        if (s > 0) {
            const int sp = s - 1;
            if (sp == 20 || sp == 2) scan_fin_load<GDN>(F, b, h, dir, wq, lr, lq, sp, PEND, fprev);
            scan_finish<GDN>(F, b, h, dir, wq, lr, lq, sp, PEND, Oprev, fprev, nwv);
        }
        if (s == 36) break;
        scan_load<GDN, NT>(F, b, h, dir, wq, lr, lq, s < 35 ? s + 1 : 35, nxt);
        if (!scan_first(s) && s != 20 && s != 2) scan_fin_load<GDN>(F, b, h, dir, wq, lr, lq, s, PEND, fcur);
        f32x4 O[NT];
#pragma unroll
        for (int t = 0; t < NT; ++t) {
            const LAS bf16_t* sp = Sb + (16 * t + lr) * 72 + 8 * lq;
            const bf16x8 s0 = *(const LAS bf16x8*)sp, s1 = *(const LAS bf16x8*)(sp + 32);
            f32x4 o = {0.f, 0.f, 0.f, 0.f};
            o = __builtin_amdgcn_mfma_f32_16x16x32_bf16(cur.Qf[0], s0, o, 0, 0, 0); o = __builtin_amdgcn_mfma_f32_16x16x32_bf16(cur.Qf[1], s1, o, 0, 0, 0);
            const f32x4 bv = unpack4(cur.bv[t]), ov = unpack4(cur.ov[t]);
            if (GDN) {
                f32x4 ms = {0.f, 0.f, 0.f, 0.f};
                ms = __builtin_amdgcn_mfma_f32_16x16x32_bf16(cur.Mf[0], s0, ms, 0, 0, 0); ms = __builtin_amdgcn_mfma_f32_16x16x32_bf16(cur.Mf[1], s1, ms, 0, 0, 0);
                S[t] = S[t] * cur.gl - ms + bv; O[t] = o + ov;
            } else { S[t] = S[t] * cur.gl + bv; O[t] = o * cur.wi + ov; }
        }
        if (!GDN) {
#pragma unroll
            for (int i = 0; i < 4; ++i) { const float den = __shfl(O[NT - 1][i], lane & 48), fl = __shfl(O[NT - 1][i], (lane & 48) + 1); const float dv = frcp(fmaxf(fabsf(den), fl));
#pragma unroll
                for (int t = 0; t < 4; ++t) O[t][i] *= dv; }
        }
#pragma unroll
        for (int t = 0; t < 4; ++t) Oprev[t] = O[t];
        fprev = fcur; cur = nxt;
    }
    VM_WAIT();
    __syncthreads();
}

__device__ __forceinline__ void swa_unit(const Frame& F, int l, int it) {
    const bool lat = it < 256; int b, kvh, qb;
    if (lat) { b = it >> 5; kvh = (it >> 4) & 1; qb = it & 15; } else { const int j = it - 256; b = j >> 2; kvh = (j >> 1) & 1; qb = j & 1; }
    const int t_o = F.wave * 64 + fresh_lane();
    const int t = t_o, lane = t & 63, w = __builtin_amdgcn_readfirstlane(t >> 6), lr = lane & 15, lq = lane >> 4;
    const int hq = kvh * 2 + (w >> 2), wrow = (w & 3) * 32;
    const int qrow = (lat ? b * SEQ : MLAT + b * CTXL) + qb * 128 + wrow;
    LAS bf16_t* Ksh = (LAS bf16_t*)F.lds; LAS bf16_t* Vt = Ksh + 4608; LAS bf16_t* Pw = Ksh + 9216 + w * 2304;
    bf16x8 Qf[2][2];
#pragma unroll
    for (int mt = 0; mt < 2; ++mt)
#pragma unroll
        for (int ks = 0; ks < 2; ++ks) Qf[mt][ks] = *(const bf16x8*)(F.Z + (size_t)(qrow + mt * 16 + lr) * ZW + ZC_SQ + hq * 64 + 32 * ks + 8 * lq);
    const float sk = F.sink[l * 4 + hq];
    float mi[2][4], li[2][4]; f32x4 O[2][4];
#pragma unroll
    for (int mt = 0; mt < 2; ++mt)
#pragma unroll
        for (int i = 0; i < 4; ++i) { mi[mt][i] = sk; li[mt][i] = 1.f; O[mt][i] = (f32x4){0.f, 0.f, 0.f, 0.f}; }
    const int ntile = lat ? 10 : 4;
#pragma unroll 1
    for (int kt = 0; kt < ntile; ++kt) {
        int krow, kpos0 = 0; bool masked = false;
        if (lat && kt < 6) { kpos0 = (qb - 1) * 128 + kt * 64; if (kpos0 < 0 || kpos0 >= SEQ) continue; krow = b * SEQ + kpos0; masked = true; }
        else { const int cj = lat ? kt - 6 : kt; krow = MLAT + b * CTXL + cj * 64; }
        __syncthreads();
        { const int r = t >> 3, seg = t & 7; const bf16_t* zr = F.Z + (size_t)(krow + r) * ZW + kvh * 64 + seg * 8;
          const v4u k = *(const v4u*)(zr + ZC_SK), v = *(const v4u*)(zr + ZC_SV);
          *(LAS v4u*)(Ksh + r * 72 + seg * 8) = k;
          Vt[(seg * 8 + 0) * 72 + r] = (bf16_t)(v.x & 0xffffu); Vt[(seg * 8 + 1) * 72 + r] = (bf16_t)(v.x >> 16);
          Vt[(seg * 8 + 2) * 72 + r] = (bf16_t)(v.y & 0xffffu); Vt[(seg * 8 + 3) * 72 + r] = (bf16_t)(v.y >> 16);
          Vt[(seg * 8 + 4) * 72 + r] = (bf16_t)(v.z & 0xffffu); Vt[(seg * 8 + 5) * 72 + r] = (bf16_t)(v.z >> 16);
          Vt[(seg * 8 + 6) * 72 + r] = (bf16_t)(v.w & 0xffffu); Vt[(seg * 8 + 7) * 72 + r] = (bf16_t)(v.w >> 16); }
        __syncthreads();
        f32x4 sc[2][4];
#pragma unroll
        for (int nt = 0; nt < 4; ++nt) { const LAS bf16_t* kp = Ksh + (nt * 16 + lr) * 72 + 8 * lq; const bf16x8 k0 = *(const LAS bf16x8*)kp, k1 = *(const LAS bf16x8*)(kp + 32);
#pragma unroll
            for (int mt = 0; mt < 2; ++mt) { f32x4 a = {0.f, 0.f, 0.f, 0.f};
                a = __builtin_amdgcn_mfma_f32_16x16x32_bf16(Qf[mt][0], k0, a, 0, 0, 0); a = __builtin_amdgcn_mfma_f32_16x16x32_bf16(Qf[mt][1], k1, a, 0, 0, 0); sc[mt][nt] = a; } }
#pragma unroll
        for (int mt = 0; mt < 2; ++mt) {
            float mx[4] = {-1e30f, -1e30f, -1e30f, -1e30f};
#pragma unroll
            for (int nt = 0; nt < 4; ++nt)
#pragma unroll
                for (int i = 0; i < 4; ++i) {
                    if (masked) { const int qpos = qb * 128 + wrow + mt * 16 + 4 * lq + i, kpos = kpos0 + nt * 16 + lr; const int dd = qpos - kpos; if (dd > 128 || dd < -128) sc[mt][nt][i] = -1e30f; }
                    mx[i] = fmaxf(mx[i], sc[mt][nt][i]); }
#pragma unroll
            for (int i = 0; i < 4; ++i) { mx[i] = fmaxf(mx[i], __shfl_xor(mx[i], 1)); mx[i] = fmaxf(mx[i], __shfl_xor(mx[i], 2)); mx[i] = fmaxf(mx[i], __shfl_xor(mx[i], 4)); mx[i] = fmaxf(mx[i], __shfl_xor(mx[i], 8)); }
            float al[4], rsum[4];
#pragma unroll
            for (int i = 0; i < 4; ++i) { const float mn = fmaxf(mi[mt][i], mx[i]); al[i] = fexp(mi[mt][i] - mn); mi[mt][i] = mn; rsum[i] = 0.f; }
#pragma unroll
            for (int nt = 0; nt < 4; ++nt)
#pragma unroll
                for (int i = 0; i < 4; ++i) { const float p = fexp(sc[mt][nt][i] - mi[mt][i]); rsum[i] += p; Pw[(mt * 16 + 4 * lq + i) * 72 + nt * 16 + lr] = (bf16_t)f2bf(p); }
#pragma unroll
            for (int i = 0; i < 4; ++i) { rsum[i] += __shfl_xor(rsum[i], 1); rsum[i] += __shfl_xor(rsum[i], 2); rsum[i] += __shfl_xor(rsum[i], 4); rsum[i] += __shfl_xor(rsum[i], 8); li[mt][i] = li[mt][i] * al[i] + rsum[i]; }
#pragma unroll
            for (int nt = 0; nt < 4; ++nt)
#pragma unroll
                for (int i = 0; i < 4; ++i) O[mt][nt][i] *= al[i];
        }
        LDS_WAIT(); asm volatile("" ::: "memory");
#pragma unroll
        for (int nt = 0; nt < 4; ++nt) { const LAS bf16_t* vp = Vt + (nt * 16 + lr) * 72 + 8 * lq; const bf16x8 v0 = *(const LAS bf16x8*)vp, v1 = *(const LAS bf16x8*)(vp + 32);
#pragma unroll
            for (int mt = 0; mt < 2; ++mt) { const LAS bf16_t* pp = Pw + (mt * 16 + lr) * 72 + 8 * lq; const bf16x8 p0 = *(const LAS bf16x8*)pp, p1 = *(const LAS bf16x8*)(pp + 32);
                O[mt][nt] = __builtin_amdgcn_mfma_f32_16x16x32_bf16(p0, v0, O[mt][nt], 0, 0, 0); O[mt][nt] = __builtin_amdgcn_mfma_f32_16x16x32_bf16(p1, v1, O[mt][nt], 0, 0, 0); } }
    }
#pragma unroll
    for (int mt = 0; mt < 2; ++mt)
#pragma unroll
        for (int i = 0; i < 4; ++i) { const float inv = frcp(li[mt][i]); bf16_t* orow = F.MIX + (size_t)(qrow + mt * 16 + 4 * lq + i) * 1024 + 256 + hq * 64 + lr;
#pragma unroll
            for (int nt = 0; nt < 4; ++nt) orow[nt * 16] = (bf16_t)f2bf(O[mt][nt][i] * inv); }
    __syncthreads();
}

__device__ __forceinline__ void gmlp_unit(const Frame& F, int l, int it) {
    const int b = it / 72, c = (it >> 2) % 18, g = it & 3;
    const int r0 = c < 16 ? b * SEQ + c * 128 : MLAT + b * CTXL + (c - 16) * 128;
    const int t_o = F.wave * 64 + fresh_lane();
    const int t = t_o, lane = t & 63, w = __builtin_amdgcn_readfirstlane(t >> 6), lr = lane & 15, lq = lane >> 4;
    LAS bf16_t* Vt = (LAS bf16_t*)F.lds;
#pragma unroll
    for (int j = 0; j < 2; ++j) { const int idx = t + 512 * j, q = idx >> 3, seg = idx & 7;
        const v4u v = *(const v4u*)(F.Z + (size_t)(r0 + q) * ZW + ZC_MV + g * 64 + seg * 8);
        Vt[(seg * 8 + 0) * 136 + q] = (bf16_t)(v.x & 0xffffu); Vt[(seg * 8 + 1) * 136 + q] = (bf16_t)(v.x >> 16);
        Vt[(seg * 8 + 2) * 136 + q] = (bf16_t)(v.y & 0xffffu); Vt[(seg * 8 + 3) * 136 + q] = (bf16_t)(v.y >> 16);
        Vt[(seg * 8 + 4) * 136 + q] = (bf16_t)(v.z & 0xffffu); Vt[(seg * 8 + 5) * 136 + q] = (bf16_t)(v.z >> 16);
        Vt[(seg * 8 + 6) * 136 + q] = (bf16_t)(v.w & 0xffffu); Vt[(seg * 8 + 7) * 136 + q] = (bf16_t)(v.w >> 16); }
    __syncthreads();
    bf16x8 Af[4];
#pragma unroll
    for (int ks = 0; ks < 4; ++ks) Af[ks] = *(const bf16x8*)(F.WSP + (size_t)g * 16384 + (16 * w + lr) * 128 + 32 * ks + 8 * lq);
    f32x4 bsv = *(const f32x4*)(F.b_s + (size_t)(l * 4 + g) * 128 + 16 * w + 4 * lq);
#pragma unroll
    for (int nt = 0; nt < 4; ++nt) { f32x4 acc = {0.f, 0.f, 0.f, 0.f};
#pragma unroll
        for (int ks = 0; ks < 4; ++ks) { const bf16x8 bfr = *(const LAS bf16x8*)(Vt + (nt * 16 + lr) * 136 + 32 * ks + 8 * lq); acc = __builtin_amdgcn_mfma_f32_16x16x32_bf16(Af[ks], bfr, acc, 0, 0, 0); }
#pragma unroll
        for (int i = 0; i < 4; ++i) { const int row = r0 + 16 * w + 4 * lq + i, col = g * 64 + nt * 16 + lr;
            const float uv = bf2f(F.Z[(size_t)row * ZW + ZC_MU + col]);
            F.MIX[(size_t)row * 1024 + 512 + col] = (bf16_t)f2bf(uv * (acc[i] + bsv[i])); } }
    __syncthreads();
}

#ifndef PROBE_KIND
#define PROBE_KIND -1
#endif
#ifndef ONLY_CASE
#define ONLY_CASE -1
#endif
struct Args { const float* in[24]; float* out; unsigned char* ws; int ph_lo, ph_hi; };
constexpr int NPH = 2 + 9 * DEPTH;
__global__ void __launch_bounds__(NWAVES * 64, 2) mk_fwd(Args args) {
    extern __shared__ __attribute__((aligned(16))) unsigned char lds[];
    const int wave_s = __builtin_amdgcn_readfirstlane((int)threadIdx.x >> 6);
    const int tid_ = wave_s * 64 + fresh_lane();
    volatile LAS unsigned* MISC = (volatile LAS unsigned*)((LAS unsigned char*)lds + MISC_OFF);
    if (tid_ < 32) MISC[tid_] = 0u;
    __syncthreads();
    unsigned* barw = (unsigned*)(args.ws + WS_CTL) + CW_BAR;
    XcdBarrier bar; bar.bar = barw; bar.x = 0; bar.st = nullptr;
    const int lo = args.ph_lo, hi = args.ph_hi;
    if (hi - lo > 1) bar = xcd_barrier_post(barw, MISC + 8, tid_);

#pragma unroll 1
    for (int ph = lo; ph < hi; ++ph) {
        int zero; asm volatile("s_mov_b32 %0, 0" : "=s"(zero));
        Frame F;
        F.lds = (LAS unsigned char*)lds;
        F.wave = wave_s;
        F.G = gridDim.x; F.gw = blockIdx.x * NWAVES + F.wave; F.NGW = F.G * NWAVES;
        const float* const* inp = args.in + zero;
        F.x = inp[0]; F.c = inp[1]; F.ctx = inp[2]; F.cctx = inp[3]; F.ada_w = inp[4]; F.ada_b = inp[5]; F.norm1_w = inp[6]; F.norm2_w = inp[7];
        F.w_in = inp[8]; F.w_out = inp[9]; F.conv_w = inp[10]; F.a_log = inp[11]; F.dt_bias = inp[12]; F.gdn_norm_w = inp[13]; F.sink = inp[14];
        F.w_s = inp[15]; F.b_s = inp[16]; F.gmlp_norm_w = inp[17]; F.ig_bias = inp[18]; F.fg_bias = inp[19]; F.mlstm_norm_w = inp[20];
        F.w1 = inp[21]; F.w2 = inp[22]; F.final_w = inp[23];
        unsigned char* ws = args.ws + zero;
        F.out = args.out + zero; F.ws = ws;
        F.MOD = (float*)(ws + WS_MOD); F.XC = (float*)(ws + WS_XC); F.CHS = (float*)(ws + WS_CHS); F.GLG = (float*)(ws + WS_GLG); F.GLM = F.GLG + 2304; F.WI = F.GLG + 4608;
        F.PEND = (float*)(ws + WS_H); F.SLAB = (float*)(ws + WS_SLAB);
        F.WIN = (bf16_t*)(ws + WS_WIN); F.WOUT = (bf16_t*)(ws + WS_WOUT); F.W1 = (bf16_t*)(ws + WS_W1); F.W2 = (bf16_t*)(ws + WS_W2); F.WSP = (bf16_t*)(ws + WS_WSP);
        F.H = (bf16_t*)(ws + WS_H); F.MIX = (bf16_t*)(ws + WS_MIX); F.Z = (bf16_t*)(ws + WS_Z); F.PG = (bf16_t*)(ws + WS_PG); F.PM = (bf16_t*)(ws + WS_PM); F.HID = (bf16_t*)(ws + WS_HID);
        int kind, l;
        if (ph == 0) { kind = 0; l = 0; } else if (ph == NPH - 1) { kind = 10; l = DEPTH - 1; } else { l = (ph - 1) / 9; kind = 1 + (ph - 1) % 9; }
        const bool last = (l == DEPTH - 1);
        const int Mrows = last ? MLAT : MALL;
        const int nrep = (kind == PROBE_KIND) ? 2 : 1;
#pragma unroll 1
        for (int rep = 0; rep < nrep; ++rep) {
        if (rep) xcd_barrier(bar, wave_s * 64 + fresh_lane());
        switch (kind) {
        case 0: if (ONLY_CASE >= 0 && ONLY_CASE != 0) break; phase_mod(F); break;
        case 1: if (ONLY_CASE >= 0 && ONLY_CASE != 1) break; convert_weights(F, l); phase_norm(F, l, 0, MALL, (l > 0 && !rep) ? NSPLIT_2 : 0, F.MOD + (size_t)((l > 0 ? l - 1 : 0) * 9 + 8) * 6144 + 5 * 1024); break;
        case 2: if (ONLY_CASE >= 0 && ONLY_CASE != 2) break; { pg8::Gemm g{F.H, F.WIN, MALL, ZW, D, D, D}; pg8::StaticOrder S; S.init(MALL, ZW, D, F.G, (int)blockIdx.x);
                  pg8::EpiBf16<0> E{F.Z, ZW}; pg8::gemm_phase<pg8::EpiBf16<0>, pg8::StaticOrder, true, true>(F.lds, g, S, E, wave_s * 64 + fresh_lane()); } break;
        case 3: if (ONLY_CASE >= 0 && ONLY_CASE != 3) break; for (int rg = blockIdx.x; rg < MALL / 16 + 288; rg += F.G) { if (rg < MALL / 16) ew_unit(F, l, rg); else chs_unit(F, l, rg - MALL / 16); } break;
        case 4: if (ONLY_CASE >= 0 && ONLY_CASE != 4) break; for (int it = blockIdx.x; it < 2304; it += F.G) { if (it < 1152) { if (!rep || PROBE_SUB != 2) gdn_prep_unit(F, l, it); } else { if (!rep || PROBE_SUB != 1) mlstm_prep_unit(F, l, it - 1152); } } break;
        case 5: if (ONLY_CASE >= 0 && ONLY_CASE != 5) break; { const int bx = blockIdx.x;
                  if (bx < 32) { if (!rep || PROBE_SUB == 0 || PROBE_SUB == 1) scan_wg<true>(F, l, bx); }
                  else if (bx < 64) { if (!rep || PROBE_SUB == 0 || PROBE_SUB == 1 || PROBE_SUB == 4) scan_wg<false>(F, l, bx - 32); }
                  else for (int it = bx - 64; it < 288 + 576; it += F.G - 64) { if (it < 288) { if (!rep || PROBE_SUB == 0 || PROBE_SUB == 2) swa_unit(F, l, it); } else { if (!rep || PROBE_SUB == 0 || PROBE_SUB == 3) gmlp_unit(F, l, it - 288); } } } break;
        case 6: case 9: { if (ONLY_CASE >= 0 && ONLY_CASE != 6) break; const bool isout = (kind == 6);
                  const int Kd = isout ? D : FF;
                  pg8::Gemm g{isout ? F.MIX : F.HID, isout ? F.WOUT : F.W2, MLAT, D, Kd, Kd, Kd}; pg8::StaticOrder S; S.init(MLAT, D, Kd, F.G, (int)blockIdx.x);
                  if (!last) S.add_split(MCTX / 256, isout ? NSPLIT_OUT : NSPLIT_2, Kd);
                  pg8::EpiResid E{rep ? (float*)(F.ws + WS_H) : F.out, rep ? (float*)(F.ws + WS_H) + (size_t)MLAT * 1024 : F.XC, F.MOD + (size_t)l * 9 * 6144 + (isout ? 2 : 5) * 1024, (float*)(F.ws + WS_SLAB)};
                  pg8::gemm_phase<pg8::EpiResid, pg8::StaticOrder, true, true>(F.lds, g, S, E, wave_s * 64 + fresh_lane()); } break;
        case 7: if (ONLY_CASE >= 0 && ONLY_CASE != 7) break; phase_norm(F, l, 1, Mrows, (!last && !rep) ? NSPLIT_OUT : 0, F.MOD + (size_t)(l * 9 + 8) * 6144 + 2 * 1024); break;
        case 8: if (ONLY_CASE >= 0 && ONLY_CASE != 8) break; { pg8::Gemm g{F.H, F.W1, Mrows, FF, D, D, D}; pg8::StaticOrder S; S.init(Mrows, FF, D, F.G, (int)blockIdx.x);
                  pg8::EpiBf16<1> E{F.HID, FF}; pg8::gemm_phase<pg8::EpiBf16<1>, pg8::StaticOrder, true, true>(F.lds, g, S, E, wave_s * 64 + fresh_lane()); } break;
        default: { const bool poison = (hi - lo > 1) && (__hip_atomic_load(barw + XB_TMO, __ATOMIC_RELAXED, __HIP_MEMORY_SCOPE_AGENT) != 0u); phase_final(F, poison); } break;
        }
        }
        if (ph + 1 < hi) xcd_barrier(bar, wave_s * 64 + fresh_lane());
    }
}

extern "C" void kernel_launch(void* const* d_in, const int* in_sizes, int n_in, void* d_out, int out_size, void* d_ws, size_t ws_size, hipStream_t stream) {
    static int grid = 0;
    if (grid == 0) {
        if (n_in != 24 || out_size != MLAT * D || ws_size < WS_END) { fprintf(stderr, "kernel_launch: unexpected shapes: n_in %d out %d ws %zu (need %zu)\n", n_in, out_size, ws_size, (size_t)WS_END); grid = -1; return; }
        int dev = 0, cus = 0, per_cu = 0;
        if (hipGetDevice(&dev) != hipSuccess || hipDeviceGetAttribute(&cus, hipDeviceAttributeMultiprocessorCount, dev) != hipSuccess) { grid = -1; return; }
        if (hipFuncSetAttribute((const void*)mk_fwd, hipFuncAttributeMaxDynamicSharedMemorySize, LDS_BYTES) != hipSuccess) { fprintf(stderr, "kernel_launch: hipFuncSetAttribute failed\n"); grid = -1; return; }
        if (hipOccupancyMaxActiveBlocksPerMultiprocessor(&per_cu, (const void*)mk_fwd, NWAVES * 64, LDS_BYTES) != hipSuccess || per_cu < 1) { fprintf(stderr, "kernel_launch: occupancy query says %d\n", per_cu); grid = -1; return; }
        (void)hipGetLastError();
        grid = cus;
        if (grid < 128) { fprintf(stderr, "kernel_launch: device too small (%d CUs)\n", grid); grid = -1; return; }
    }
    if (grid < 0) return;
    (void)hipMemsetAsync((char*)d_ws + WS_CTL, 0, CTL_ZERO_BYTES, stream);
    Args a{};
    for (int i = 0; i < 24; ++i) a.in[i] = (const float*)d_in[i];
    a.out = (float*)d_out; a.ws = (unsigned char*)d_ws;
#if MK_PER_PHASE
    for (int p = 0; p < NPH; ++p) { a.ph_lo = p; a.ph_hi = p + 1; hipLaunchKernelGGL(mk_fwd, dim3(grid), dim3(NWAVES * 64), LDS_BYTES, stream, a); }
#else
    a.ph_lo = 0; a.ph_hi = NPH;
    void* kargs[] = {&a};
    hipError_t e = hipLaunchCooperativeKernel((const void*)mk_fwd, dim3(grid), dim3(NWAVES * 64), kargs, LDS_BYTES, stream);
    if (e != hipSuccess) fprintf(stderr, "kernel_launch: cooperative launch failed: %s (grid %d)\n", hipGetErrorString(e), grid);
#endif
}
```

Baseline: 3.705 ms.

## Prefetch loads across many phases, double-buffer weights, restructure adaLN GEMV

Several unrelated changes land together. The adaLN GEMV is redone as per-workgroup column blocks with the K reduction split across waves through LDS. Many phases (norm, rope/ew, SWA K/V tiles, gMLP, weight transpose) now issue their global loads ahead of use into registers, and bf16 packing uses the hardware convert. Converted weights are double-buffered per layer parity, and the in-projection and MLP1 GEMMs get a compile-time uniform K-tile count. Probe hooks are also extended. The aim is to hide memory latency and cut scalar overhead, at the cost of more registers and more workspace.

```diff
diff --git a/kernel.hip b/kernel.hip
--- a/kernel.hip
+++ b/kernel.hip
@@ -104,10 +104,10 @@
     }
 };
 
-template <class Epi, class Sched, bool ALIGN_EPI = false, bool SP2 = false>
+template <class Epi, class Sched, bool ALIGN_EPI = false, bool SP2 = false, bool UNIFORM_NT = false>
 __device__ __forceinline__ void gemm_phase(PG8_LAS unsigned char* lds, const Gemm g, const Sched& S, const Epi& E, int tid_in) {
     int tid_o = tid_in; asm volatile("" : "+v"(tid_o)); const int tid = tid_o, wid = __builtin_amdgcn_readfirstlane(tid >> 6), lane = tid & 63, wr = wid >> 2, wc = wid & 3, fr = lane & 15, fq = lane >> 4;
-    const int lda = g.lda, ldb = g.ldb;
+    const int lda = g.lda, ldb = g.ldb; const int nt_uniform = g.K / BK;
     unsigned voffA[2], voffB[2];
 #pragma unroll
     for (int i = 0; i < 2; ++i) { int R, C; stage_rc(tid * 16 + i * 8192, R, C); const int Rb = Epi::PERM ? ((R & ~31) + perm32(R & 31)) : R;
@@ -159,7 +159,7 @@
     for (;;) {
         const bool has_next = S.next(ui + 1, nxt);
         const char* nA = has_next ? (const char*)g.A + (size_t)nxt.pm * tstepA + (size_t)nxt.kofs * 2 : cA; const char* nB = has_next ? (const char*)g.Bt + (size_t)nxt.pn * tstepB + (size_t)nxt.kofs * 2 : cB;
-        const int nt = cur.nt;
+        const int nt = UNIFORM_NT ? nt_uniform : cur.nt;
         for (int t = 0; t < nt; t += 2) {
             const bool last = (t == nt - 2);
             const char* a1 = cA + (size_t)(t + 1) * kstep;
@@ -245,7 +245,9 @@
 constexpr size_t WS_PM = 298 * MiB;
 constexpr size_t WS_HID = 109 * MiB;
 constexpr size_t WS_SLAB = 254 * MiB;
-constexpr size_t WS_END = 343 * MiB;
+constexpr size_t WS_WSET2 = 343 * MiB;
+constexpr size_t WSET_STRIDE = WS_WSET2 - 2 * MiB;
+constexpr size_t WS_END = 369 * MiB;
 constexpr int NSPLIT_OUT = 4, NSPLIT_2 = 8;
 constexpr int CW_BAR = 1024;
 constexpr int LDS_BYTES = 147456;
@@ -259,8 +261,10 @@
 typedef short bf16x8 __attribute__((ext_vector_type(8)));
 #define LDS_WAIT() asm volatile("s_waitcnt lgkmcnt(0)" ::: "memory")
 #define VM_WAIT() asm volatile("s_waitcnt vmcnt(0)" ::: "memory")
-__device__ __forceinline__ unsigned f2bf(float f) { unsigned u = __builtin_bit_cast(unsigned, f); return (u + 0x7fffu + ((u >> 16) & 1u)) >> 16; }
-__device__ __forceinline__ unsigned pk2(float lo, float hi) { return f2bf(lo) | (f2bf(hi) << 16); }
+typedef float f32x2_ __attribute__((ext_vector_type(2)));
+typedef __bf16 bf16x2_ __attribute__((ext_vector_type(2)));
+__device__ __forceinline__ unsigned pk2(float lo, float hi) { const f32x2_ v = {lo, hi}; const bf16x2_ r = __builtin_convertvector(v, bf16x2_); return __builtin_bit_cast(unsigned, r); }
+__device__ __forceinline__ unsigned f2bf(float f) { return pk2(f, 0.f) & 0xffffu; }
 __device__ __forceinline__ float bf2f(unsigned v) { return __builtin_bit_cast(float, v << 16); }
 __device__ __forceinline__ float bflo(unsigned w) { return __builtin_bit_cast(float, w << 16); }
 __device__ __forceinline__ float bfhi(unsigned w) { return __builtin_bit_cast(float, w & 0xffff0000u); }
@@ -373,35 +377,41 @@
 __device__ __forceinline__ int fresh_lane() { int t; asm volatile("v_mbcnt_lo_u32_b32 %0, -1, 0\n\tv_mbcnt_hi_u32_b32 %0, -1, %0" : "=v"(t)); return t; }
 __device__ __forceinline__ void phase_mod(const Frame& F) {
     LAS float* sact = (LAS float*)F.lds;
+    LAS float* part = sact + 9 * 1024;
     const int lane0 = fresh_lane(), tid0 = F.wave * 64 + lane0;
     for (int i = tid0; i < 9 * 1024; i += NWAVES * 64) { const float v = i < 8192 ? F.c[i] : F.cctx[i - 8192]; sact[i] = v * frcp(1.f + fexp(-v)); }
     __syncthreads();
-    for (int task = F.gw; task < DEPTH * 384; task += F.NGW) {
-        const int lane = fresh_lane();
-        const int l = task / 384, cg = task % 384, col = cg * 16 + (lane & 15), kq = lane >> 4;
-        const float* w = F.ada_w + (size_t)l * 1024 * 6144 + col;
-        float acc[9];
-#pragma unroll
-        for (int b = 0; b < 9; ++b) acc[b] = 0.f;
-#pragma unroll 4
-        for (int k = kq; k < 1024; k += 4) { const float wv = w[(size_t)k * 6144];
-#pragma unroll
-            for (int b = 0; b < 9; ++b) acc[b] += sact[b * 1024 + k] * wv; }
-#pragma unroll
-        for (int b = 0; b < 9; ++b) { acc[b] += __shfl_xor(acc[b], 16); acc[b] += __shfl_xor(acc[b], 32); }
-        if (kq == 0) { const float bias = F.ada_b[l * 6144 + col];
-#pragma unroll
-            for (int b = 0; b < 9; ++b) F.MOD[(l * 9 + b) * 6144 + col] = acc[b] + bias; }
-    }
-    __syncthreads();
+    for (int task = blockIdx.x; task < DEPTH * 48; task += F.G) {
+        const int lane = fresh_lane(), tid = F.wave * 64 + lane;
+        const int l = task / 48, cg = task % 48, col = cg * 128 + 2 * lane, k0 = F.wave * 128;
+        const float* w = F.ada_w + (size_t)l * 1024 * 6144 + (size_t)k0 * 6144 + col;
+        float a0[9], a1[9];
+#pragma unroll
+        for (int b = 0; b < 9; ++b) { a0[b] = 0.f; a1[b] = 0.f; }
+#pragma unroll 8
+        for (int k = 0; k < 128; ++k) { const f32x2_ wv = *(const f32x2_*)(w + (size_t)k * 6144);
+#pragma unroll
+            for (int b = 0; b < 9; ++b) { const float sv = sact[b * 1024 + k0 + k]; a0[b] += sv * wv[0]; a1[b] += sv * wv[1]; } }
+#pragma unroll
+        for (int b = 0; b < 9; ++b) { part[(F.wave * 9 + b) * 128 + 2 * lane] = a0[b]; part[(F.wave * 9 + b) * 128 + 2 * lane + 1] = a1[b]; }
+        __syncthreads();
+        for (int o = tid; o < 9 * 128; o += NWAVES * 64) { const int b = o >> 7, cc = o & 127; float s = F.ada_b[l * 6144 + cg * 128 + cc];
+#pragma unroll
+            for (int wv = 0; wv < 8; ++wv) s += part[(wv * 9 + b) * 128 + cc];
+            F.MOD[(l * 9 + b) * 6144 + cg * 128 + cc] = s; }
+        __syncthreads();
+    }
 }
 
 __device__ __forceinline__ void transpose_item(const float* W, int K, int N, int Ndst, bf16_t* WT, LAS float* scr, int item, int lane, bool remap) {
     const int nblk = Ndst / 32, kb = item / nblk, nb = item % nblk, k0 = 64 * kb, n0 = 32 * nb;
     const int n = n0 + (lane & 31);
     const int src = remap ? (n < 1024 ? n : n < 3072 ? n + 16 : n < 3088 ? n - 2048 : n < 3104 ? n : -1) : n;
-#pragma unroll 8
-    for (int i = 0; i < 32; ++i) { const int kk = 2 * i + (lane >> 5); scr[kk * 33 + (lane & 31)] = src >= 0 ? W[(size_t)(k0 + kk) * N + src] : 0.f; }
+    float wv[32]; const int srcc = src >= 0 ? src : 0;
+#pragma unroll
+    for (int i = 0; i < 32; ++i) wv[i] = W[(size_t)(k0 + 2 * i + (lane >> 5)) * N + srcc];
+#pragma unroll
+    for (int i = 0; i < 32; ++i) scr[(2 * i + (lane >> 5)) * 33 + (lane & 31)] = src >= 0 ? wv[i] : 0.f;
     LDS_WAIT(); asm volatile("" ::: "memory");
     const int c = lane & 7;
 #pragma unroll
@@ -410,32 +420,45 @@
         *(v4u*)(WT + (size_t)(n0 + nn) * K + k0 + 8 * c) = o; }
     LDS_WAIT(); asm volatile("" ::: "memory");
 }
-__device__ __forceinline__ void convert_weights(const Frame& F, int l) {
+__device__ __forceinline__ void convert_weights(const Frame& F, int l, int gw, int ngw) {
     LAS float* scr = (LAS float*)(F.lds + F.wave * 16384);
+    unsigned char* wb = F.ws + (size_t)(l & 1) * WSET_STRIDE;
+    bf16_t* dWIN = (bf16_t*)(wb + WS_WIN); bf16_t* dWOUT = (bf16_t*)(wb + WS_WOUT); bf16_t* dW1 = (bf16_t*)(wb + WS_W1); bf16_t* dW2 = (bf16_t*)(wb + WS_W2); bf16_t* dWSP = (bf16_t*)(wb + WS_WSP);
     constexpr int I_IN = 16 * (ZW / 32), I_OUT = 16 * 32, I_1 = 16 * 128, I_2 = 64 * 32, I_S = 128;
-    for (int it = F.gw; it < I_IN + I_OUT + I_1 + I_2 + I_S; it += F.NGW) {
+    for (int it = gw; it < I_IN + I_OUT + I_1 + I_2 + I_S; it += ngw) {
         int r = it; const int lane = fresh_lane();
-        if (r < I_IN) { transpose_item(F.w_in + (size_t)l * 1024 * 3104, 1024, 3104, ZW, F.WIN, scr, r, lane, true); continue; } r -= I_IN;
-        if (r < I_OUT) { transpose_item(F.w_out + (size_t)l * 1024 * 1024, 1024, 1024, 1024, F.WOUT, scr, r, lane, false); continue; } r -= I_OUT;
-        if (r < I_1) { transpose_item(F.w1 + (size_t)l * 1024 * 4096, 1024, 4096, 4096, F.W1, scr, r, lane, false); continue; } r -= I_1;
-        if (r < I_2) { transpose_item(F.w2 + (size_t)l * 4096 * 1024, 4096, 1024, 1024, F.W2, scr, r, lane, false); continue; } r -= I_2;
+        if (r < I_IN) { transpose_item(F.w_in + (size_t)l * 1024 * 3104, 1024, 3104, ZW, dWIN, scr, r, lane, true); continue; } r -= I_IN;
+        if (r < I_OUT) { transpose_item(F.w_out + (size_t)l * 1024 * 1024, 1024, 1024, 1024, dWOUT, scr, r, lane, false); continue; } r -= I_OUT;
+        if (r < I_1) { transpose_item(F.w1 + (size_t)l * 1024 * 4096, 1024, 4096, 4096, dW1, scr, r, lane, false); continue; } r -= I_1;
+        if (r < I_2) { transpose_item(F.w2 + (size_t)l * 4096 * 1024, 4096, 1024, 1024, dW2, scr, r, lane, false); continue; } r -= I_2;
         { const float* s = F.w_s + (size_t)l * 65536 + r * 512 + lane * 8; const f32x4 a = *(const f32x4*)s, b = *(const f32x4*)(s + 4);
-          v4u o; o.x = pk2(a[0], a[1]); o.y = pk2(a[2], a[3]); o.z = pk2(b[0], b[1]); o.w = pk2(b[2], b[3]); *(v4u*)(F.WSP + r * 512 + lane * 8) = o; }
+          v4u o; o.x = pk2(a[0], a[1]); o.y = pk2(a[2], a[3]); o.z = pk2(b[0], b[1]); o.w = pk2(b[2], b[3]); *(v4u*)(dWSP + r * 512 + lane * 8) = o; }
     }
 }
 
 __device__ __forceinline__ void phase_norm(const Frame& F, int l, int which, int nrows, int nslab, const float* sgate) {
     const float* nwp = (which == 0 ? F.norm1_w : F.norm2_w) + l * 1024;
     const bool init = (which == 0 && l == 0);
-    for (int m = F.gw; m < nrows; m += F.NGW) {
-        const int lane = fresh_lane();
+    const int lane = fresh_lane();
+    f32x4 nwv[4];
+#pragma unroll
+    for (int j = 0; j < 4; ++j) nwv[j] = *(const f32x4*)(nwp + 256 * j + 4 * lane);
+    int m = F.gw; if (m >= nrows) return;
+    f32x4 v[4], vn[4];
+    { const bool lat = m < MLAT; const float* src = init ? (lat ? F.x + (size_t)m * 1024 : F.ctx + (size_t)(m - MLAT) * 1024) : (lat ? F.out + (size_t)m * 1024 : F.XC + (size_t)(m - MLAT) * 1024);
+#pragma unroll
+      for (int j = 0; j < 4; ++j) v[j] = *(const f32x4*)(src + 256 * j + 4 * lane); }
+    for (; m < nrows; m += F.NGW) {
         const bool lat = m < MLAT; const int bm = lat ? (m >> 11) : 8;
         float* xrow = lat ? F.out + (size_t)m * 1024 : F.XC + (size_t)(m - MLAT) * 1024;
-        const float* src = init ? (lat ? F.x + (size_t)m * 1024 : F.ctx + (size_t)(m - MLAT) * 1024) : xrow;
         const float* mod = F.MOD + (l * 9 + bm) * 6144 + (which == 0 ? 0 : 3 * 1024);
-        f32x4 v[4]; float s = 0.f;
-#pragma unroll
-        for (int j = 0; j < 4; ++j) v[j] = *(const f32x4*)(src + 256 * j + 4 * lane);
+        f32x4 shv[4], scv[4];
+#pragma unroll
+        for (int j = 0; j < 4; ++j) { const int col = 256 * j + 4 * lane; shv[j] = *(const f32x4*)(mod + col); scv[j] = *(const f32x4*)(mod + 1024 + col); }
+        const int mn = m + F.NGW;
+        if (mn < nrows) { const bool latn = mn < MLAT; const float* srcn = init ? (latn ? F.x + (size_t)mn * 1024 : F.ctx + (size_t)(mn - MLAT) * 1024) : (latn ? F.out + (size_t)mn * 1024 : F.XC + (size_t)(mn - MLAT) * 1024);
+#pragma unroll
+            for (int j = 0; j < 4; ++j) vn[j] = *(const f32x4*)(srcn + 256 * j + 4 * lane); }
         const bool red = !lat && nslab > 0;
         if (red) {
 #pragma unroll
@@ -443,6 +466,7 @@
                 for (int k = 0; k < nslab; ++k) a += *(const f32x4*)(F.SLAB + ((size_t)k * MCTX + (m - MLAT)) * 1024 + 256 * j + 4 * lane);
                 v[j] += a * *(const f32x4*)(sgate + 256 * j + 4 * lane); }
         }
+        float s = 0.f;
 #pragma unroll
         for (int j = 0; j < 4; ++j) s += (v[j][0] * v[j][0] + v[j][1] * v[j][1]) + (v[j][2] * v[j][2] + v[j][3] * v[j][3]);
         const float rstd = frsq(wave_sum(s) * (1.f / 1024.f) + EPS);
@@ -450,10 +474,11 @@
         for (int j = 0; j < 4; ++j) {
             const int col = 256 * j + 4 * lane;
             if (init || red) *(f32x4*)(xrow + col) = v[j];
-            const f32x4 nw = *(const f32x4*)(nwp + col), sh = *(const f32x4*)(mod + col), sc = *(const f32x4*)(mod + 1024 + col);
-            const f32x4 hh = (v[j] * rstd * nw) * (sc + 1.0f) + sh;
+            const f32x4 hh = (v[j] * rstd * nwv[j]) * (scv[j] + 1.0f) + shv[j];
             *(v2u*)(F.H + (size_t)m * 1024 + col) = pack4(hh);
         }
+#pragma unroll
+        for (int j = 0; j < 4; ++j) v[j] = vn[j];
     }
 }
 __device__ __forceinline__ void phase_final(const Frame& F, bool poison) {
@@ -465,8 +490,11 @@
         for (int j = 0; j < 4; ++j) { v[j] = *(const f32x4*)(xrow + 256 * j + 4 * lane); s += (v[j][0] * v[j][0] + v[j][1] * v[j][1]) + (v[j][2] * v[j][2] + v[j][3] * v[j][3]); }
         float rstd = frsq(wave_sum(s) * (1.f / 1024.f) + EPS);
         if (poison) rstd = __builtin_nanf("");
-#pragma unroll
-        for (int j = 0; j < 4; ++j) { const int col = 256 * j + 4 * lane; const f32x4 nw = *(const f32x4*)(F.final_w + col); *(f32x4*)(xrow + col) = v[j] * rstd * nw; }
+        f32x4 nwv[4];
+#pragma unroll
+        for (int j = 0; j < 4; ++j) nwv[j] = *(const f32x4*)(F.final_w + 256 * j + 4 * lane);
+#pragma unroll
+        for (int j = 0; j < 4; ++j) *(f32x4*)(xrow + 256 * j + 4 * lane) = v[j] * rstd * nwv[j];
     }
 }
 
@@ -474,31 +502,37 @@
     const int r0 = rg * 16;
     const int t_o = F.wave * 64 + fresh_lane();
     const int tid = t_o, lane_ = t_o & 63, wave_ = __builtin_amdgcn_readfirstlane(t_o >> 6);
-#pragma unroll 1
+    unsigned short ra[6], rb[6];
+#pragma unroll
+    for (int j = 0; j < 6; ++j) { const int idx = tid + 512 * j, rr = idx / 192, pr = idx % 192, hd = pr >> 5, f = pr & 31;
+        const bf16_t* p = F.Z + (size_t)(r0 + rr) * ZW + (hd < 4 ? ZC_SQ + hd * 64 : ZC_SK + (hd - 4) * 64) + f; ra[j] = p[0]; rb[j] = p[32]; }
+#pragma unroll
     for (int j = 0; j < 6; ++j) {
         const int idx = tid + 512 * j, rr = idx / 192, pr = idx % 192, hd = pr >> 5, f = pr & 31, row = r0 + rr;
-        const int col = (hd < 4 ? ZC_SQ + hd * 64 : ZC_SK + (hd - 4) * 64) + f;
-        bf16_t* p = F.Z + (size_t)row * ZW + col;
+        bf16_t* p = F.Z + (size_t)row * ZW + (hd < 4 ? ZC_SQ + hd * 64 : ZC_SK + (hd - 4) * 64) + f;
+        const float t1 = bf2f(ra[j]), t2 = bf2f(rb[j]);
         if (row < MLAT) {
             const int t = row & (SEQ - 1); const float pos = (float)(f < 16 ? (t >> 6) : (t & 63));
             const float inv = __builtin_amdgcn_exp2f(-(float)(f & 15) * 0.8304820237218406f);
-            const float ang = pos * inv; const float rev = ang * 0.15915494309189535f; const float cs = __builtin_amdgcn_cosf(rev), sn = __builtin_amdgcn_sinf(rev);
-            const float t1 = bf2f(p[0]), t2 = bf2f(p[32]); const float sc = hd < 4 ? 0.125f : 1.0f;
+            const float rev = pos * inv * 0.15915494309189535f; const float cs = __builtin_amdgcn_cosf(rev), sn = __builtin_amdgcn_sinf(rev);
+            const float sc = hd < 4 ? 0.125f : 1.0f;
             p[0] = (bf16_t)f2bf((t1 * cs - t2 * sn) * sc); p[32] = (bf16_t)f2bf((t1 * sn + t2 * cs) * sc);
         } else if (hd < 4) {
-            p[0] = (bf16_t)f2bf(bf2f(p[0]) * 0.125f); p[32] = (bf16_t)f2bf(bf2f(p[32]) * 0.125f);
-        }
-    }
-#pragma unroll 1
+            p[0] = (bf16_t)f2bf(t1 * 0.125f); p[32] = (bf16_t)f2bf(t2 * 0.125f);
+        }
+    }
+    v2u ur[2], vr[2];
+#pragma unroll
+    for (int j = 0; j < 2; ++j) { const bf16_t* zr = F.Z + (size_t)(r0 + 2 * wave_ + j) * ZW + 4 * lane_; ur[j] = *(const v2u*)(zr + ZC_MU); vr[j] = *(const v2u*)(zr + ZC_MV); }
+    const f32x4 gnw = *(const f32x4*)(F.gmlp_norm_w + l * 256 + 4 * lane_);
+#pragma unroll
     for (int j = 0; j < 2; ++j) {
-        const int row = r0 + 2 * wave_ + j;
-        bf16_t* pu = F.Z + (size_t)row * ZW + ZC_MU + 4 * lane_; bf16_t* pv = F.Z + (size_t)row * ZW + ZC_MV + 4 * lane_;
-        f32x4 u = unpack4(*(const v2u*)pu), v = unpack4(*(const v2u*)pv); float ss = 0.f;
+        bf16_t* zr = F.Z + (size_t)(r0 + 2 * wave_ + j) * ZW + 4 * lane_;
+        f32x4 u = unpack4(ur[j]), v = unpack4(vr[j]); float ss = 0.f;
 #pragma unroll
         for (int e = 0; e < 4; ++e) { u[e] = geluf_(u[e]); v[e] = geluf_(v[e]); ss += v[e] * v[e]; }
         const float rs = frsq(wave_sum(ss) * (1.f / 256.f) + EPS);
-        const f32x4 nw = *(const f32x4*)(F.gmlp_norm_w + l * 256 + 4 * lane_);
-        *(v2u*)pu = pack4(u); *(v2u*)pv = pack4(v * rs * nw);
+        *(v2u*)(zr + ZC_MU) = pack4(u); *(v2u*)(zr + ZC_MV) = pack4(v * rs * gnw);
     }
 }
 __device__ __forceinline__ void chs_unit(const Frame& F, int l, int ck) {
@@ -516,7 +550,8 @@
     __syncthreads();
 }
 
-__device__ __forceinline__ void gdn_prep_unit(const Frame& F, int l, int u) {
+__device__ __forceinline__ void gdn_prep_unit(const Frame& F, int l, int u, int stop = 99, bf16_t* PGo = nullptr) {
+    if (!PGo) PGo = F.PG;
     const int b = u / 144, h = (u / 36) & 3, cidx = u % 36;
     const int row0 = chunk_row0(b, cidx);
     const int seg_lo = cidx < 4 ? MLAT + b * CTXL : b * SEQ, seg_hi = seg_lo + (cidx < 4 ? CTXL : SEQ);
@@ -536,10 +571,14 @@
 #pragma unroll
         for (int j = 0; j < 5; ++j) { const float* wp = F.conv_w + (size_t)(l * 5 + j) * 768 + part * 256 + h * 64 + d0; cw[j][0] = wp[0]; cw[j][1] = wp[1]; }
         float win[20][2];
-#pragma unroll
-        for (int rr = 0; rr < 20; ++rr) { const int row = row0 + rg * 16 - 2 + rr; unsigned wv = 0u;
-            if (row >= seg_lo && row < seg_hi) wv = *(const unsigned*)(F.Z + (size_t)row * ZW + zcol);
-            win[rr][0] = bflo(wv); win[rr][1] = bfhi(wv); }
+        unsigned raw[20];
+        { const int rbase = row0 + rg * 16 - 2; const bf16_t* zc = F.Z + zcol;
+#pragma unroll
+          for (int rr = 0; rr < 20; ++rr) { int row = rbase + rr; row = row < seg_lo ? seg_lo : (row >= seg_hi ? seg_hi - 1 : row); raw[rr] = *(const unsigned*)(zc + (size_t)row * ZW); }
+          asm volatile("" : "+v"(raw[0]), "+v"(raw[1]), "+v"(raw[2]), "+v"(raw[3]), "+v"(raw[4]), "+v"(raw[5]), "+v"(raw[6]), "+v"(raw[7]), "+v"(raw[8]), "+v"(raw[9]));
+          asm volatile("" : "+v"(raw[10]), "+v"(raw[11]), "+v"(raw[12]), "+v"(raw[13]), "+v"(raw[14]), "+v"(raw[15]), "+v"(raw[16]), "+v"(raw[17]), "+v"(raw[18]), "+v"(raw[19]));
+#pragma unroll
+          for (int rr = 0; rr < 20; ++rr) { const int row = rbase + rr; const unsigned wv = (row >= seg_lo && row < seg_hi) ? raw[rr] : 0u; win[rr][0] = bflo(wv); win[rr][1] = bfhi(wv); } }
 #pragma unroll
         for (int i = 0; i < 16; ++i) { float a0 = 0.f, a1 = 0.f;
 #pragma unroll
@@ -552,6 +591,7 @@
         bS[d * 64 + p] = sigmoidf_(bb);
     }
     __syncthreads();
+    if (stop <= 1) return;
     {
         const int combo = t >> 2, sub = t & 3, row = combo & 63, part = combo >> 6;
         float v[16]; float ss = 0.f;
@@ -577,6 +617,7 @@
             gcS[d * 64 + p] = s; if (lane == 63) totS[d] = s; }
     }
     __syncthreads();
+    if (stop <= 2) return;
 #pragma unroll
     for (int k2 = 0; k2 < 2; ++k2) {
         const int tt = 2 * w + k2, mt = tt >> 2, nt = tt & 3;
@@ -593,34 +634,34 @@
                 const bool strict = d == 0 ? (m < n) : (m > n); const bool incl = d == 0 ? (m <= n) : (m >= n);
                 const float e = fexp(incl ? (gcn - gcm) : 0.f);
                 av[i] = strict ? bn * accG[i] * e : 0.f; tv[i] = incl ? 0.125f * accQ[i] * e : 0.f; }
-            if (d == 0) *(LAS f32x4*)(As + n * 68 + m0) = av;
-            else { f32x4 rv; rv[0] = av[3]; rv[1] = av[2]; rv[2] = av[1]; rv[3] = av[0]; *(LAS f32x4*)(As + 4352 + (63 - n) * 68 + 60 - m0) = rv; }
+#pragma unroll
+            for (int i = 0; i < 4; ++i) { const int si = d ? 63 - n : n, sj = d ? 63 - (m0 + i) : m0 + i; As[d * 4352 + (si >> 1) * 136 + sj * 2 + (si & 1)] = av[i]; }
             *(LAS v2u*)(At + d * 4608 + n * 72 + m0) = pack4(tv);
         }
     }
     __syncthreads();
+    if (stop <= 3) return;
     if (w < 2) {
         const int d = w; const LAS float* Ad = As + d * 4352;
         float tr[64]; int lane_o = lane;
-        f32x4 rowv[2][16];
-        rowv[1][0] = *(const LAS f32x4*)(Ad + 1 * 68);
-#pragma unroll
-        for (int i = 0; i < 64; ++i) {
-            if (i + 1 < 64) {
-#pragma unroll
-                for (int j4 = 0; j4 < i + 1; j4 += 4) rowv[(i + 1) & 1][j4 >> 2] = *(const LAS f32x4*)(Ad + (i + 1) * 68 + j4);
+#pragma unroll
+        for (int ip = 0; ip < 32; ++ip) {
+            const int i0 = 2 * ip;
+            f32x4 rv[32];
+#pragma unroll
+            for (int jp = 0; jp <= ip; ++jp) rv[jp] = *(const LAS f32x4*)(Ad + ip * 136 + 4 * jp);
+            asm volatile("" : "+v"(lane_o) :: "memory");
+            f32x2_ a0 = {0.f, 0.f}, a1 = {0.f, 0.f}, a2 = {0.f, 0.f}, a3 = {0.f, 0.f};
+#pragma unroll
+            for (int jp = 0; jp < ip; ++jp) {
+                const f32x2_ ta = {tr[2 * jp], tr[2 * jp]}, tb = {tr[2 * jp + 1], tr[2 * jp + 1]};
+                const f32x2_ va = {rv[jp][0], rv[jp][1]}, vb = {rv[jp][2], rv[jp][3]};
+                if (jp & 1) { a2 += va * ta; a3 += vb * tb; } else { a0 += va * ta; a1 += vb * tb; }
             }
-            asm volatile("" : "+v"(lane_o) :: "memory");
-            float a0 = 0.f, a1 = 0.f, a2 = 0.f, a3 = 0.f;
-#pragma unroll
-            for (int j4 = 0; j4 < i; j4 += 4) {
-                const f32x4 av = rowv[i & 1][j4 >> 2];
-                a0 += av[0] * tr[j4];
-                if (j4 + 1 < i) a1 += av[1] * tr[j4 + 1];
-                if (j4 + 2 < i) a2 += av[2] * tr[j4 + 2];
-                if (j4 + 3 < i) a3 += av[3] * tr[j4 + 3];
-            }
-            tr[i] = (lane_o == i ? 1.f : 0.f) - ((a0 + a1) + (a2 + a3));
+            const f32x2_ sum = (a0 + a1) + (a2 + a3);
+            const float t0 = (lane_o == i0 ? 1.f : 0.f) - sum[0];
+            tr[i0] = t0;
+            tr[i0 + 1] = (lane_o == i0 + 1 ? 1.f : 0.f) - sum[1] - rv[ip][1] * t0;
         }
         const int pb = d ? 63 - lane : lane; const float sb = bS[d * 64 + pb], sbe = sb * fexp(gcS[d * 64 + pb]);
         LAS bf16_t* T0 = Tb + d * 9216; LAS bf16_t* T1 = T0 + 4608;
@@ -628,6 +669,7 @@
         for (int i = 0; i < 64; ++i) { const int pa = d ? 63 - i : i; T0[pa * 72 + pb] = (bf16_t)f2bf(tr[i] * sb); T1[pa * 72 + pb] = (bf16_t)f2bf(tr[i] * sbe); }
     }
     __syncthreads();
+    if (stop <= 4) return;
 #pragma unroll 1
     for (int d = 0; d < 2; ++d) {
         const int ud = u * 2 + d; const float tot = totS[d];
@@ -645,7 +687,7 @@
         }
         __syncthreads();
         {
-            const int prod = w >> 1; bf16_t* gout = F.PG + (size_t)ud * 16384 + prod * 4096;
+            const int prod = w >> 1; bf16_t* gout = PGo + (size_t)ud * 16384 + prod * 4096;
             const LAS bf16_t* Aop = prod == 0 ? WTd : prod == 1 ? Kt : prod == 2 ? WT : Ad;
             const LAS bf16_t* Bop = prod == 0 ? Kt : prod == 1 ? UTd : prod == 2 ? Ad : UT;
 #pragma unroll
@@ -656,7 +698,7 @@
                 const int off = (prod == 0 || prod == 2) ? ((nt * 2 + (mt >> 1)) * 64 + ((mt & 1) * 2 + (lq >> 1)) * 16 + lr) * 8 + 4 * (lq & 1) : ((mt * 4 + nt) * 64 + lane) * 4;
                 *(v2u*)(gout + off) = pack4(acc); }
         }
-        if (t == 0) F.GLG[ud] = fexp(tot);
+        if (t == 0 && PGo == F.PG) F.GLG[ud] = fexp(tot);
         __syncthreads();
     }
 }
@@ -737,6 +779,10 @@
     __syncthreads();
 }
 
+__device__ __forceinline__ void l2_touch(const void* gsrc, unsigned lds_dst) {
+    unsigned keep;
+    asm volatile("s_mov_b32 %0, m0\n\ts_mov_b32 m0, %2\n\ts_nop 0\n\tglobal_load_lds_dword %1, off\n\ts_mov_b32 m0, %0" : "=&s"(keep) : "v"(gsrc), "s"(lds_dst) : "memory");
+}
 template <int NT> struct ScanOps { bf16x8 Qf[2], Mf[2]; v2u bv[NT], ov[NT]; float gl; f32x4 wi; };
 template <bool GDN, int NT> __device__ __forceinline__ void scan_load(const Frame& F, int b, int h, int dir, int wq, int lr, int lq, int s, ScanOps<NT>& o) {
     const int cidx = dir ? (s < 4 ? 3 - s : 39 - s) : s;
@@ -790,7 +836,7 @@
                 F.MIX[(size_t)row * 1024 + (GDN ? 0 : 768) + h * 64 + dv] = (bf16_t)f2bf(O[t][i] * ss[i] * nwv[t] * gate); } }
     }
 }
-template <bool GDN> __device__ __forceinline__ void scan_wg(const Frame& F, int l, int bh) {
+template <bool GDN> __device__ __forceinline__ void scan_wg(const Frame& F, int l, int bh, bool nofin = false) {
     constexpr int NT = GDN ? 4 : 5;
     const int b = bh >> 2, h = bh & 3;
     const int lane = fresh_lane(), dir = F.wave >> 2, wq = F.wave & 3, lr = lane & 15, lq = lane >> 4;
@@ -821,7 +867,7 @@
         if (s > 0) {
             const int sp = s - 1;
             if (sp == 20 || sp == 2) scan_fin_load<GDN>(F, b, h, dir, wq, lr, lq, sp, PEND, fprev);
-            scan_finish<GDN>(F, b, h, dir, wq, lr, lq, sp, PEND, Oprev, fprev, nwv);
+            if (!nofin) scan_finish<GDN>(F, b, h, dir, wq, lr, lq, sp, PEND, Oprev, fprev, nwv);
         }
         if (s == 36) break;
         scan_load<GDN, NT>(F, b, h, dir, wq, lr, lq, s < 35 ? s + 1 : 35, nxt);
@@ -873,20 +919,22 @@
     for (int mt = 0; mt < 2; ++mt)
 #pragma unroll
         for (int i = 0; i < 4; ++i) { mi[mt][i] = sk; li[mt][i] = 1.f; O[mt][i] = (f32x4){0.f, 0.f, 0.f, 0.f}; }
-    const int ntile = lat ? 10 : 4;
+    const int lo = lat ? (qb == 0 ? 2 : 0) : 0, nloc = lat ? ((qb == 15 ? 4 : 6) - lo) : 0, ntile = nloc + 4;
+    const int sr = t >> 3, sseg = t & 7;
+    v4u kreg, vreg;
+    { const int krow0 = nloc > 0 ? b * SEQ + (qb - 1) * 128 + lo * 64 : MLAT + b * CTXL;
+      const bf16_t* zr = F.Z + (size_t)(krow0 + sr) * ZW + kvh * 64 + sseg * 8; kreg = *(const v4u*)(zr + ZC_SK); vreg = *(const v4u*)(zr + ZC_SV); }
 #pragma unroll 1
-    for (int kt = 0; kt < ntile; ++kt) {
-        int krow, kpos0 = 0; bool masked = false;
-        if (lat && kt < 6) { kpos0 = (qb - 1) * 128 + kt * 64; if (kpos0 < 0 || kpos0 >= SEQ) continue; krow = b * SEQ + kpos0; masked = true; }
-        else { const int cj = lat ? kt - 6 : kt; krow = MLAT + b * CTXL + cj * 64; }
+    for (int j = 0; j < ntile; ++j) {
+        const bool masked = j < nloc; const int kpos0 = (qb - 1) * 128 + (lo + j) * 64;
         __syncthreads();
-        { const int r = t >> 3, seg = t & 7; const bf16_t* zr = F.Z + (size_t)(krow + r) * ZW + kvh * 64 + seg * 8;
-          const v4u k = *(const v4u*)(zr + ZC_SK), v = *(const v4u*)(zr + ZC_SV);
-          *(LAS v4u*)(Ksh + r * 72 + seg * 8) = k;
-          Vt[(seg * 8 + 0) * 72 + r] = (bf16_t)(v.x & 0xffffu); Vt[(seg * 8 + 1) * 72 + r] = (bf16_t)(v.x >> 16);
-          Vt[(seg * 8 + 2) * 72 + r] = (bf16_t)(v.y & 0xffffu); Vt[(seg * 8 + 3) * 72 + r] = (bf16_t)(v.y >> 16);
-          Vt[(seg * 8 + 4) * 72 + r] = (bf16_t)(v.z & 0xffffu); Vt[(seg * 8 + 5) * 72 + r] = (bf16_t)(v.z >> 16);
-          Vt[(seg * 8 + 6) * 72 + r] = (bf16_t)(v.w & 0xffffu); Vt[(seg * 8 + 7) * 72 + r] = (bf16_t)(v.w >> 16); }
+        { *(LAS v4u*)(Ksh + sr * 72 + sseg * 8) = kreg;
+          Vt[(sseg * 8 + 0) * 72 + sr] = (bf16_t)(vreg.x & 0xffffu); Vt[(sseg * 8 + 1) * 72 + sr] = (bf16_t)(vreg.x >> 16);
+          Vt[(sseg * 8 + 2) * 72 + sr] = (bf16_t)(vreg.y & 0xffffu); Vt[(sseg * 8 + 3) * 72 + sr] = (bf16_t)(vreg.y >> 16);
+          Vt[(sseg * 8 + 4) * 72 + sr] = (bf16_t)(vreg.z & 0xffffu); Vt[(sseg * 8 + 5) * 72 + sr] = (bf16_t)(vreg.z >> 16);
+          Vt[(sseg * 8 + 6) * 72 + sr] = (bf16_t)(vreg.w & 0xffffu); Vt[(sseg * 8 + 7) * 72 + sr] = (bf16_t)(vreg.w >> 16); }
+        if (j + 1 < ntile) { const int jn = j + 1; const int krown = jn < nloc ? b * SEQ + (qb - 1) * 128 + (lo + jn) * 64 : MLAT + b * CTXL + (jn - nloc) * 64;
+            const bf16_t* zr = F.Z + (size_t)(krown + sr) * ZW + kvh * 64 + sseg * 8; kreg = *(const v4u*)(zr + ZC_SK); vreg = *(const v4u*)(zr + ZC_SV); }
         __syncthreads();
         f32x4 sc[2][4];
 #pragma unroll
@@ -953,14 +1001,22 @@
 #pragma unroll
     for (int ks = 0; ks < 4; ++ks) Af[ks] = *(const bf16x8*)(F.WSP + (size_t)g * 16384 + (16 * w + lr) * 128 + 32 * ks + 8 * lq);
     f32x4 bsv = *(const f32x4*)(F.b_s + (size_t)(l * 4 + g) * 128 + 16 * w + 4 * lq);
+    unsigned short uraw[4][4];
+#pragma unroll
+    for (int nt = 0; nt < 4; ++nt)
+#pragma unroll
+        for (int i = 0; i < 4; ++i) uraw[nt][i] = F.Z[(size_t)(r0 + 16 * w + 4 * lq + i) * ZW + ZC_MU + g * 64 + nt * 16 + lr];
+    f32x4 accs[4];
 #pragma unroll
     for (int nt = 0; nt < 4; ++nt) { f32x4 acc = {0.f, 0.f, 0.f, 0.f};
 #pragma unroll
         for (int ks = 0; ks < 4; ++ks) { const bf16x8 bfr = *(const LAS bf16x8*)(Vt + (nt * 16 + lr) * 136 + 32 * ks + 8 * lq); acc = __builtin_amdgcn_mfma_f32_16x16x32_bf16(Af[ks], bfr, acc, 0, 0, 0); }
+        accs[nt] = acc; }
+#pragma unroll
+    for (int nt = 0; nt < 4; ++nt)
 #pragma unroll
         for (int i = 0; i < 4; ++i) { const int row = r0 + 16 * w + 4 * lq + i, col = g * 64 + nt * 16 + lr;
-            const float uv = bf2f(F.Z[(size_t)row * ZW + ZC_MU + col]);
-            F.MIX[(size_t)row * 1024 + 512 + col] = (bf16_t)f2bf(uv * (acc[i] + bsv[i])); } }
+            F.MIX[(size_t)row * 1024 + 512 + col] = (bf16_t)f2bf(bf2f(uraw[nt][i]) * (accs[nt][i] + bsv[i])); }
     __syncthreads();
 }
 
@@ -1000,11 +1056,12 @@
         F.out = args.out + zero; F.ws = ws;
         F.MOD = (float*)(ws + WS_MOD); F.XC = (float*)(ws + WS_XC); F.CHS = (float*)(ws + WS_CHS); F.GLG = (float*)(ws + WS_GLG); F.GLM = F.GLG + 2304; F.WI = F.GLG + 4608;
         F.PEND = (float*)(ws + WS_H); F.SLAB = (float*)(ws + WS_SLAB);
-        F.WIN = (bf16_t*)(ws + WS_WIN); F.WOUT = (bf16_t*)(ws + WS_WOUT); F.W1 = (bf16_t*)(ws + WS_W1); F.W2 = (bf16_t*)(ws + WS_W2); F.WSP = (bf16_t*)(ws + WS_WSP);
         F.H = (bf16_t*)(ws + WS_H); F.MIX = (bf16_t*)(ws + WS_MIX); F.Z = (bf16_t*)(ws + WS_Z); F.PG = (bf16_t*)(ws + WS_PG); F.PM = (bf16_t*)(ws + WS_PM); F.HID = (bf16_t*)(ws + WS_HID);
         int kind, l;
         if (ph == 0) { kind = 0; l = 0; } else if (ph == NPH - 1) { kind = 10; l = DEPTH - 1; } else { l = (ph - 1) / 9; kind = 1 + (ph - 1) % 9; }
         const bool last = (l == DEPTH - 1);
+        { unsigned char* wb = ws + (size_t)(l & 1) * WSET_STRIDE;
+          F.WIN = (bf16_t*)(wb + WS_WIN); F.WOUT = (bf16_t*)(wb + WS_WOUT); F.W1 = (bf16_t*)(wb + WS_W1); F.W2 = (bf16_t*)(wb + WS_W2); F.WSP = (bf16_t*)(wb + WS_WSP); }
         const int Mrows = last ? MLAT : MALL;
         const int nrep = (kind == PROBE_KIND) ? 2 : 1;
 #pragma unroll 1
@@ -1012,14 +1069,14 @@
         if (rep) xcd_barrier(bar, wave_s * 64 + fresh_lane());
         switch (kind) {
         case 0: if (ONLY_CASE >= 0 && ONLY_CASE != 0) break; phase_mod(F); break;
-        case 1: if (ONLY_CASE >= 0 && ONLY_CASE != 1) break; convert_weights(F, l); phase_norm(F, l, 0, MALL, (l > 0 && !rep) ? NSPLIT_2 : 0, F.MOD + (size_t)((l > 0 ? l - 1 : 0) * 9 + 8) * 6144 + 5 * 1024); break;
+        case 1: if (ONLY_CASE >= 0 && ONLY_CASE != 1) break; convert_weights(F, l, F.gw, F.NGW); phase_norm(F, l, 0, MALL, (l > 0 && !rep) ? NSPLIT_2 : 0, F.MOD + (size_t)((l > 0 ? l - 1 : 0) * 9 + 8) * 6144 + 5 * 1024); break;
         case 2: if (ONLY_CASE >= 0 && ONLY_CASE != 2) break; { pg8::Gemm g{F.H, F.WIN, MALL, ZW, D, D, D}; pg8::StaticOrder S; S.init(MALL, ZW, D, F.G, (int)blockIdx.x);
-                  pg8::EpiBf16<0> E{F.Z, ZW}; pg8::gemm_phase<pg8::EpiBf16<0>, pg8::StaticOrder, true, true>(F.lds, g, S, E, wave_s * 64 + fresh_lane()); } break;
+                  pg8::EpiBf16<0> E{F.Z, ZW}; pg8::gemm_phase<pg8::EpiBf16<0>, pg8::StaticOrder, true, true, true>(F.lds, g, S, E, wave_s * 64 + fresh_lane()); } break;
         case 3: if (ONLY_CASE >= 0 && ONLY_CASE != 3) break; for (int rg = blockIdx.x; rg < MALL / 16 + 288; rg += F.G) { if (rg < MALL / 16) ew_unit(F, l, rg); else chs_unit(F, l, rg - MALL / 16); } break;
-        case 4: if (ONLY_CASE >= 0 && ONLY_CASE != 4) break; for (int it = blockIdx.x; it < 2304; it += F.G) { if (it < 1152) { if (!rep || PROBE_SUB != 2) gdn_prep_unit(F, l, it); } else { if (!rep || PROBE_SUB != 1) mlstm_prep_unit(F, l, it - 1152); } } break;
+        case 4: if (ONLY_CASE >= 0 && ONLY_CASE != 4) break; for (int it = blockIdx.x; it < 2304; it += F.G) { if (it < 1152) { if (!rep) gdn_prep_unit(F, l, it); else if (PROBE_SUB != 2) gdn_prep_unit(F, l, it, PROBE_SUB >= 10 ? PROBE_SUB - 10 : 99, (bf16_t*)(F.ws + WS_H)); } else { if (!rep || PROBE_SUB != 1) mlstm_prep_unit(F, l, it - 1152); } } break;
         case 5: if (ONLY_CASE >= 0 && ONLY_CASE != 5) break; { const int bx = blockIdx.x;
-                  if (bx < 32) { if (!rep || PROBE_SUB == 0 || PROBE_SUB == 1) scan_wg<true>(F, l, bx); }
-                  else if (bx < 64) { if (!rep || PROBE_SUB == 0 || PROBE_SUB == 1 || PROBE_SUB == 4) scan_wg<false>(F, l, bx - 32); }
+                  if (bx < 32) { if (!rep || PROBE_SUB == 0 || PROBE_SUB == 1 || PROBE_SUB == 5) scan_wg<true>(F, l, bx, rep && PROBE_SUB == 5); }
+                  else if (bx < 64) { if (!rep || PROBE_SUB == 0 || PROBE_SUB == 1 || PROBE_SUB == 4 || PROBE_SUB == 5) scan_wg<false>(F, l, bx - 32, rep && PROBE_SUB == 5); }
                   else for (int it = bx - 64; it < 288 + 576; it += F.G - 64) { if (it < 288) { if (!rep || PROBE_SUB == 0 || PROBE_SUB == 2) swa_unit(F, l, it); } else { if (!rep || PROBE_SUB == 0 || PROBE_SUB == 3) gmlp_unit(F, l, it - 288); } } } break;
         case 6: case 9: { if (ONLY_CASE >= 0 && ONLY_CASE != 6) break; const bool isout = (kind == 6);
                   const int Kd = isout ? D : FF;
@@ -1029,7 +1086,7 @@
                   pg8::gemm_phase<pg8::EpiResid, pg8::StaticOrder, true, true>(F.lds, g, S, E, wave_s * 64 + fresh_lane()); } break;
         case 7: if (ONLY_CASE >= 0 && ONLY_CASE != 7) break; phase_norm(F, l, 1, Mrows, (!last && !rep) ? NSPLIT_OUT : 0, F.MOD + (size_t)(l * 9 + 8) * 6144 + 2 * 1024); break;
         case 8: if (ONLY_CASE >= 0 && ONLY_CASE != 8) break; { pg8::Gemm g{F.H, F.W1, Mrows, FF, D, D, D}; pg8::StaticOrder S; S.init(Mrows, FF, D, F.G, (int)blockIdx.x);
-                  pg8::EpiBf16<1> E{F.HID, FF}; pg8::gemm_phase<pg8::EpiBf16<1>, pg8::StaticOrder, true, true>(F.lds, g, S, E, wave_s * 64 + fresh_lane()); } break;
+                  pg8::EpiBf16<1> E{F.HID, FF}; pg8::gemm_phase<pg8::EpiBf16<1>, pg8::StaticOrder, true, true, true>(F.lds, g, S, E, wave_s * 64 + fresh_lane()); } break;
         default: { const bool poison = (hi - lo > 1) && (__hip_atomic_load(barw + XB_TMO, __ATOMIC_RELAXED, __HIP_MEMORY_SCOPE_AGENT) != 0u); phase_final(F, poison); } break;
         }
         }
```

Measured after the change: 3.517 ms. 1.05x faster.
